# Kernel optimization log

Hardware: AMD Instinct MI355X
Metric: run time of the kernel (lower is better)

The kernel has to match this reference:

```python
"""Two consecutive layers of a hybrid parallel-head-group backbone for a diffusion / flow-matching generator over latent tokens.

Inputs:
  x      (BATCH, SEQ, D_MODEL)      noisy latent tokens (flattened GRID_W-wide latent grid)
  c      (BATCH, D_MODEL)           per-sample conditioning (timestep + pooled condition)
  ctx    (BATCH, CTX_LEN, D_MODEL)  context tokens, an un-noised prefix passing through the same layers
  c_ctx  (D_MODEL,)                 learned constant modulation vector for context tokens
  per-layer weights stacked over DEPTH (see setup_inputs)
Output:
  (BATCH, SEQ, D_MODEL) latent stream after DEPTH layers.

Each layer: adaLN modulation (shift, scale, gate) -> one combined input projection whose columns are
partitioned among three head groups [short gated conv | differential attention with 2-D axial rotary |
multi-scale pooling], each with its own SiLU gate path -> concatenation -> one output projection ->
DeepNorm post-LayerNorm residual x <- LN(alpha * x + gate * out).
"""
import math
import jax, jax.numpy as jnp
from jax import lax
import numpy as np

D_MODEL = 2048
BATCH = 4
SEQ = 4096
DEPTH = 2

GRID_W = 64
CTX_LEN = 256
D_MIX = D_MODEL
D_CONV = D_MIX // 4
D_ATTN = D_MIX // 2
D_POOL = D_MIX // 4
N_HEADS = 8
V_DIM = D_ATTN // N_HEADS
QK_DIM = V_DIM // 2
ATTN_SCALE = QK_DIM ** -0.5
Q_BLOCK = 128
CONV_W = 3
POOL_WINDOWS = (2, 4, 8, 16)
N_POOL_GROUPS = 4
POOL_GROUP = D_POOL // N_POOL_GROUPS
ROPE_THETA = 10000.0
LN_EPS = 1e-5
RMS_EPS = 1e-5
DEEPNORM_ALPHA = (2 * DEPTH) ** 0.25
DEEPNORM_BETA = (8 * DEPTH) ** -0.25
SPLIT_SIZES = (D_CONV, D_CONV, D_CONV, D_CONV, D_ATTN, D_ATTN, D_ATTN, D_ATTN, D_POOL, D_POOL)
SPLIT_POINTS = tuple(int(s) for s in np.cumsum(SPLIT_SIZES)[:-1])
D_IN = sum(SPLIT_SIZES)
ATT_K_OFF = 4 * D_CONV + D_ATTN
ATT_V_END = 4 * D_CONV + 3 * D_ATTN


def _layernorm(x, g, b):
    xf = x.astype(jnp.float32)
    mu = jnp.mean(xf, axis=-1, keepdims=True)
    var = jnp.mean(jnp.square(xf - mu), axis=-1, keepdims=True)
    return ((xf - mu) * lax.rsqrt(var + LN_EPS) * g + b).astype(x.dtype)


def _qk_heads(t):
    return t.reshape(t.shape[0], t.shape[1], N_HEADS, 2, QK_DIM)


def _v_heads(t):
    return t.reshape(t.shape[0], t.shape[1], N_HEADS, V_DIM)


def _rope_axial(x, rows, cols):
    half = QK_DIM // 2
    n = half // 2
    inv = ROPE_THETA ** (-jnp.arange(n, dtype=jnp.float32) / n)

    def rot(v, pos):
        ang = pos.astype(jnp.float32)[:, None] * inv
        cos = jnp.cos(ang)[None, :, None, None, :]
        sin = jnp.sin(ang)[None, :, None, None, :]
        v1, v2 = v[..., :n], v[..., n:]
        return jnp.concatenate([v1 * cos - v2 * sin, v1 * sin + v2 * cos], axis=-1)

    xf = x.astype(jnp.float32)
    return jnp.concatenate([rot(xf[..., :half], rows), rot(xf[..., half:], cols)], axis=-1).astype(x.dtype)


def _diff_attn(qb, k_all, v_all, lam):
    s = jnp.einsum('bqhid,bkhid->bhiqk', qb.astype(jnp.float32) * ATTN_SCALE, k_all.astype(jnp.float32))
    p = jax.nn.softmax(s, axis=-1)
    a = p[:, :, 0] - lam * p[:, :, 1]
    return jnp.einsum('bhqk,bkhe->bqhe', a.astype(v_all.dtype), v_all)


def _diff_subln(o, g, lam_init):
    of = o.astype(jnp.float32)
    y = of * lax.rsqrt(jnp.mean(jnp.square(of), axis=-1, keepdims=True) + RMS_EPS) * g * (1.0 - lam_init)
    return y.reshape(o.shape[0], o.shape[1], D_ATTN).astype(o.dtype)


def _short_conv(u, b_gate, c_gate, g, w):
    v = c_gate * u
    T = u.shape[1]
    vp = jnp.pad(v, ((0, 0), (1, 1), (0, 0)))
    y = vp[:, :T] * w[0] + vp[:, 1:T + 1] * w[1] + vp[:, 2:] * w[2]
    return jax.nn.silu(g) * (b_gate * y)


def _multiscale_pool(u, g, pool_w_l, pool_scale_l):
    B, T, _ = u.shape
    ug = u.reshape(B, T, N_POOL_GROUPS, POOL_GROUP).astype(jnp.float32)
    csum = jnp.concatenate([jnp.zeros_like(ug[:, :1]), jnp.cumsum(ug, axis=1)], axis=1)
    t = jnp.arange(T)
    diffs = []
    for gi, w in enumerate(POOL_WINDOWS):
        lo = jnp.clip(t - w // 2, 0, T)
        hi = jnp.clip(t + w - w // 2, 0, T)
        mean = (csum[:, hi, gi] - csum[:, lo, gi]) / (hi - lo).astype(jnp.float32)[None, :, None]
        diffs.append(mean - ug[:, :, gi])
    d = jnp.stack(diffs, axis=2).astype(u.dtype)
    y = jnp.einsum('btgc,gcd->btgd', d, pool_w_l).reshape(B, T, D_POOL) * pool_scale_l
    return jax.nn.silu(g) * y


def _mix_output(parts, att, lam_init, conv_w_l, subln_g_l, pool_w_l, pool_scale_l, w_out_l):
    cu, cb, cc, cg, _q, _k, _v, ag, pu, pg = parts
    y_conv = _short_conv(cu, cb, cc, cg, conv_w_l)
    y_attn = jax.nn.silu(ag) * _diff_subln(att, subln_g_l, lam_init)
    y_pool = _multiscale_pool(pu, pg, pool_w_l, pool_scale_l)
    return jnp.concatenate([y_conv, y_attn, y_pool], axis=-1) @ w_out_l


def setup_inputs(seed: int = 0) -> dict:
    key = jax.random.key(seed)
    ks = jax.random.split(key, 18)
    f32 = jnp.float32

    def nrm(k, shape, s):
        return s * jax.random.normal(k, shape, f32)

    return {
        'x': nrm(ks[0], (BATCH, SEQ, D_MODEL), 1.0),
        'c': nrm(ks[1], (BATCH, D_MODEL), 1.0),
        'ctx': nrm(ks[2], (BATCH, CTX_LEN, D_MODEL), 1.0),
        'c_ctx': nrm(ks[3], (D_MODEL,), 1.0),
        'w_mod': nrm(ks[4], (DEPTH, D_MODEL, 3 * D_MODEL), 0.5 * D_MODEL ** -0.5),
        'b_mod': nrm(ks[5], (DEPTH, 3 * D_MODEL), 0.02),
        'w_in': nrm(ks[6], (DEPTH, D_MODEL, D_IN), D_MODEL ** -0.5),
        'conv_w': nrm(ks[7], (DEPTH, CONV_W, D_CONV), CONV_W ** -0.5),
        'lam_q1': nrm(ks[8], (DEPTH, QK_DIM), 0.1),
        'lam_k1': nrm(ks[9], (DEPTH, QK_DIM), 0.1),
        'lam_q2': nrm(ks[10], (DEPTH, QK_DIM), 0.1),
        'lam_k2': nrm(ks[11], (DEPTH, QK_DIM), 0.1),
        'subln_g': 1.0 + nrm(ks[12], (DEPTH, V_DIM), 0.02),
        'pool_w': nrm(ks[13], (DEPTH, N_POOL_GROUPS, POOL_GROUP, POOL_GROUP), POOL_GROUP ** -0.5),
        'pool_scale': 1.0 + nrm(ks[14], (DEPTH, D_POOL), 0.02),
        'w_out': nrm(ks[15], (DEPTH, D_MIX, D_MODEL), DEEPNORM_BETA * D_MIX ** -0.5),
        'ln_g': 1.0 + nrm(ks[16], (DEPTH, D_MODEL), 0.02),
        'ln_b': nrm(ks[17], (DEPTH, D_MODEL), 0.02),
    }


def reference(x, c, ctx, c_ctx, w_mod, b_mod, w_in, conv_w, lam_q1, lam_k1, lam_q2, lam_k2,
              subln_g, pool_w, pool_scale, w_out, ln_g, ln_b):
    B, L, _ = x.shape
    ROWS = L // GRID_W
    rows = jnp.repeat(jnp.arange(ROWS, dtype=jnp.int32), GRID_W)
    cols = jnp.broadcast_to(jnp.arange(GRID_W, dtype=jnp.int32)[None, :], (ROWS, GRID_W)).reshape(-1)
    n_blk = L // Q_BLOCK
    xl, xc = x, ctx
    for l in range(DEPTH):
        last = l == DEPTH - 1
        sh_l, sc_l, g_l = jnp.split(jax.nn.silu(c) @ w_mod[l] + b_mod[l], 3, axis=-1)
        sh_c, sc_c, g_c = jnp.split(jax.nn.silu(c_ctx) @ w_mod[l] + b_mod[l], 3, axis=-1)
        hl = xl * (1.0 + sc_l[:, None, :]) + sh_l[:, None, :]
        hc = xc * (1.0 + sc_c) + sh_c
        lam_init = 0.8 - 0.6 * math.exp(-0.3 * l)
        lam = (jnp.exp(jnp.sum(lam_q1[l].astype(jnp.float32) * lam_k1[l].astype(jnp.float32)))
               - jnp.exp(jnp.sum(lam_q2[l].astype(jnp.float32) * lam_k2[l].astype(jnp.float32)))
               + lam_init)
        parts_l = jnp.split(hl @ w_in[l], SPLIT_POINTS, axis=-1)
        ql = _rope_axial(_qk_heads(parts_l[4]), rows, cols)
        kl = _rope_axial(_qk_heads(parts_l[5]), rows, cols)
        vl = _v_heads(parts_l[6])
        if last:
            kc, vc = jnp.split(hc @ w_in[l][:, ATT_K_OFF:ATT_V_END], 2, axis=-1)
            parts_c = None
        else:
            parts_c = jnp.split(hc @ w_in[l], SPLIT_POINTS, axis=-1)
            kc, vc = parts_c[5], parts_c[6]
        kc = _qk_heads(kc)
        vc = _v_heads(vc)
        k_all = jnp.concatenate([kc, kl], axis=1)
        v_all = jnp.concatenate([vc, vl], axis=1)
        q_blocks = ql.reshape(B, n_blk, Q_BLOCK, N_HEADS, 2, QK_DIM).swapaxes(0, 1)
        att_l = lax.map(lambda qb: _diff_attn(qb, k_all, v_all, lam), q_blocks)
        att_l = att_l.swapaxes(0, 1).reshape(B, L, N_HEADS, V_DIM)
        out_l = _mix_output(parts_l, att_l, lam_init, conv_w[l], subln_g[l], pool_w[l], pool_scale[l], w_out[l])
        xl_new = _layernorm(DEEPNORM_ALPHA * xl + g_l[:, None, :] * out_l, ln_g[l], ln_b[l])
        if not last:
            att_c = _diff_attn(_qk_heads(parts_c[4]), kc, vc, lam)
            out_c = _mix_output(parts_c, att_c, lam_init, conv_w[l], subln_g[l], pool_w[l], pool_scale[l], w_out[l])
            xc = _layernorm(DEEPNORM_ALPHA * xc + g_c * out_c, ln_g[l], ln_b[l])
        xl = xl_new
    return xl
```

## Files before the change

### kernel.hip

```cpp
#include <hip/hip_runtime.h>
#include <hip/hip_cooperative_groups.h>
#include <cstdio>
#include <cstdint>
namespace cg = cooperative_groups;
__device__ __forceinline__ int otid() { int t = threadIdx.x; asm volatile("" : "+v"(t)); return t; }
namespace pg8 {
#define PG8_LAS __attribute__((address_space(3)))
typedef unsigned short bf16_t;
typedef short bf16x8 __attribute__((ext_vector_type(8)));
typedef float f32x4 __attribute__((ext_vector_type(4)));
typedef unsigned u32x4 __attribute__((ext_vector_type(4)));
constexpr int BM = 256, BK = 64, HALF = 128, HTB = HALF * BK * 2  , STAGE_BYTES = 8 * HTB, NXCD = 8, WGM = 8;

__host__ __device__ __forceinline__ int lds_byte(int r, int c) { const int st = (r >> 4) * 2 + (c >> 5), rr = r & 15, cc = c & 31, ob = rr * 64 + cc * 2; return st * 1024 + (ob ^ (((ob >> 9) & 1) << 5)); }
__host__ __device__ __forceinline__ void stage_rc(int b, int& R, int& C) { const int st = b / 1024, sb = b % 1024, swz = sb ^ (((sb >> 9) & 1) << 5); R = (st >> 1) * 16 + swz / 64; C = (st & 1) * 32 + (swz % 64) / 2; }
__host__ __device__ __forceinline__ int perm32(int rho) { const int n = rho >> 4, i = rho & 15; return 8 * (i >> 2) + 4 * n + (i & 3); }

struct Unit { int pm, pn; };
struct Gemm { const bf16_t* A; const bf16_t* Bt; int M, N, K; };

struct StaticOrder {
    int nM, nN, nwg, G, c;
    __host__ __device__ void init(int M, int N, int G_, int c_) { nM = M / BM; nN = N / BM; nwg = nM * nN; G = G_; c = c_; }
    __host__ __device__ bool next(int i, Unit& u) const {
        const long L = (long)i * G + c; if (L >= nwg) return false;
        int wgid = (int)L; { const int q = nwg / NXCD, r = nwg % NXCD, xcd = wgid % NXCD, off = wgid / NXCD; wgid = (xcd < r ? xcd * (q + 1) : r * (q + 1) + (xcd - r) * q) + off; }
        const int nig = WGM * nN, gid = wgid / nig, fm = gid * WGM, gsz = (nM - fm) < WGM ? (nM - fm) : WGM;
        u.pm = fm + ((wgid % nig) % gsz); u.pn = (wgid % nig) / gsz; return true;
    }
    __device__ __forceinline__ void a_ready(const Unit&) const {}
    __device__ __forceinline__ void done(const Unit&) const {}
};

__device__ __forceinline__ unsigned cvt_pk_bf16(float lo, float hi) { unsigned r; asm volatile("v_cvt_pk_bf16_f32 %0, %1, %2" : "=v"(r) : "v"(lo), "v"(hi)); return r; }

template <class Epi, class Sched, bool ALIGN_EPI = false, bool SP2 = false>
__device__ __forceinline__ void gemm_phase(PG8_LAS unsigned char* lds, const Gemm g, const Sched& S, const Epi& E) {
    const int tid = otid(), wid = __builtin_amdgcn_readfirstlane(tid >> 6), lane = tid & 63, wr = wid >> 2, wc = wid & 3, fr = lane & 15, fq = lane >> 4;
    const int K = g.K, nt = K / BK;
    unsigned voffA[2], voffB[2];
#pragma unroll
    for (int i = 0; i < 2; ++i) { int R, C; stage_rc(tid * 16 + i * 8192, R, C); const int Rb = Epi::PERM ? ((R & ~31) + perm32(R & 31)) : R;
        voffA[i] = (unsigned)(R * K + C) * 2u; voffB[i] = (unsigned)(Rb * K + C) * 2u; }
    const size_t kstep = (size_t)(BK * 2);
    const size_t hstep = (size_t)HALF * K * 2;
    const size_t tstep = 2 * hstep;
    const unsigned ldsw = (unsigned)wid * 1024u;
    const int aoff = lds_byte(wr * 64 + fr, fq * 8), boff = lds_byte(wc * 32 + fr, fq * 8);
#define PG8_SA(b, h) (((b) * 2 + (h)) * HTB)
#define PG8_SB(b, h) ((4 + (b) * 2 + (h)) * HTB)
#define PG8_STAGE(bufoff, gbase, voff) do { _Pragma("unroll") for (int _i = 0; _i < 2; ++_i) \
        __builtin_amdgcn_global_load_lds((const unsigned*)((const char*)(gbase) + (voff)[_i]), (PG8_LAS unsigned*)(lds + (bufoff) + ldsw + _i * 8192), 16, 0, 0); } while (0)
#define PG8_LDA(dst, b, h) do { _Pragma("unroll") for (int m = 0; m < 4; ++m) _Pragma("unroll") for (int k = 0; k < 2; ++k) dst[m][k] = *(const PG8_LAS bf16x8*)(lds + PG8_SA(b, h) + aoff + m * 2048 + k * 1024); } while (0)
#define PG8_LDB(dst, b, h) do { _Pragma("unroll") for (int n = 0; n < 2; ++n) _Pragma("unroll") for (int k = 0; k < 2; ++k) dst[n][k] = *(const PG8_LAS bf16x8*)(lds + PG8_SB(b, h) + boff + n * 2048 + k * 1024); } while (0)
#define PG8_MMA(ai, bj, At, Bt) do { __builtin_amdgcn_s_setprio(1); _Pragma("unroll") for (int m = 0; m < 4; ++m) _Pragma("unroll") for (int n = 0; n < 2; ++n) _Pragma("unroll") for (int k = 0; k < 2; ++k) \
        acc[ai][bj][m][n] = __builtin_amdgcn_mfma_f32_16x16x32_bf16(Bt[n][k], At[m][k], acc[ai][bj][m][n], 0, 0, 0); __builtin_amdgcn_s_setprio(0); } while (0)
#define PG8_WAIT_V(n) asm volatile("s_waitcnt vmcnt(" #n ")" ::: "memory")
#define PG8_WAIT_L(n) asm volatile("s_waitcnt lgkmcnt(" #n ")" ::: "memory")
#define PG8_BAR __builtin_amdgcn_s_barrier()
#define PG8_SCHED __builtin_amdgcn_sched_barrier(0)
    Unit cur, nxt; int ui = 0;
    if (!S.next(0, cur)) return;
    f32x4 acc[2][2][4][2];
#pragma unroll
    for (int a = 0; a < 2; ++a)
#pragma unroll
        for (int b = 0; b < 2; ++b)
#pragma unroll
            for (int m = 0; m < 4; ++m)
#pragma unroll
                for (int n = 0; n < 2; ++n) acc[a][b][m][n] = (f32x4){0.f, 0.f, 0.f, 0.f};
    bf16x8 At[4][2], B0[2][2], B1[2][2];
    const char* cA = (const char*)g.A + (size_t)cur.pm * tstep; const char* cB = (const char*)g.Bt + (size_t)cur.pn * tstep;
    S.a_ready(cur);
    if constexpr (SP2) {
        PG8_STAGE(PG8_SB(0, 0), cB, voffB); PG8_STAGE(PG8_SB(0, 1), cB + hstep, voffB); PG8_STAGE(PG8_SA(0, 0), cA, voffA); PG8_STAGE(PG8_SA(0, 1), cA + hstep, voffA);
        if (wr == 1) PG8_BAR;
        PG8_WAIT_V(2); PG8_BAR;
        PG8_STAGE(PG8_SB(1, 0), cB + kstep, voffB); PG8_STAGE(PG8_SA(1, 0), cA + kstep, voffA); PG8_STAGE(PG8_SB(1, 1), cB + hstep + kstep, voffB);
        PG8_WAIT_V(6); PG8_BAR;
    } else {
        PG8_STAGE(PG8_SB(0, 0), cB, voffB); PG8_STAGE(PG8_SA(0, 0), cA, voffA); PG8_STAGE(PG8_SB(0, 1), cB + hstep, voffB); PG8_STAGE(PG8_SA(0, 1), cA + hstep, voffA);
        if (wr == 1) PG8_BAR;
        PG8_WAIT_V(4); PG8_BAR;
        PG8_STAGE(PG8_SB(1, 0), cB + kstep, voffB); PG8_STAGE(PG8_SA(1, 0), cA + kstep, voffA); PG8_STAGE(PG8_SB(1, 1), cB + hstep + kstep, voffB);
        PG8_WAIT_V(6); PG8_BAR;
    }
    for (;;) {
        const bool has_next = S.next(ui + 1, nxt);
        const char* nA = has_next ? (const char*)g.A + (size_t)nxt.pm * tstep : cA; const char* nB = has_next ? (const char*)g.Bt + (size_t)nxt.pn * tstep : cB;
        for (int t = 0; t < nt; t += 2) {
            const bool last = (t == nt - 2);
            const char* a1 = cA + (size_t)(t + 1) * kstep;
            const char* a2 = last ? nA : cA + (size_t)(t + 2) * kstep; const char* b2 = last ? nB : cB + (size_t)(t + 2) * kstep;
            const char* a3 = a2 + kstep; const char* b3 = b2 + kstep;
            if (last && has_next) S.a_ready(nxt);
            if constexpr (SP2) {
            PG8_LDB(B0, 0, 0); PG8_LDB(B1, 0, 1); PG8_SCHED; PG8_LDA(At, 0, 0); PG8_STAGE(PG8_SA(1, 1), a1 + hstep, voffA);
            PG8_WAIT_V(8); PG8_WAIT_L(0); PG8_BAR; PG8_MMA(0, 0, At, B0); PG8_MMA(0, 1, At, B1); PG8_BAR; PG8_SCHED;
            PG8_LDA(At, 0, 1); PG8_STAGE(PG8_SB(0, 0), b2, voffB); PG8_STAGE(PG8_SB(0, 1), b2 + hstep, voffB); PG8_STAGE(PG8_SA(0, 0), a2, voffA);
            PG8_WAIT_V(8); PG8_WAIT_L(0); PG8_BAR; PG8_MMA(1, 0, At, B0); PG8_MMA(1, 1, At, B1); PG8_BAR; PG8_SCHED;
            PG8_LDB(B0, 1, 0); PG8_LDB(B1, 1, 1); PG8_SCHED; PG8_LDA(At, 1, 0); PG8_STAGE(PG8_SA(0, 1), a2 + hstep, voffA);
            PG8_WAIT_V(8); PG8_WAIT_L(0); PG8_BAR; PG8_MMA(0, 0, At, B0); PG8_MMA(0, 1, At, B1); PG8_BAR; PG8_SCHED;
            PG8_LDA(At, 1, 1); PG8_STAGE(PG8_SB(1, 0), b3, voffB); PG8_STAGE(PG8_SB(1, 1), b3 + hstep, voffB); PG8_STAGE(PG8_SA(1, 0), a3, voffA);
            PG8_WAIT_V(8); PG8_WAIT_L(0); PG8_BAR; PG8_MMA(1, 0, At, B0); PG8_MMA(1, 1, At, B1); PG8_BAR; PG8_SCHED;
            } else {
            PG8_LDB(B0, 0, 0); PG8_SCHED; PG8_LDA(At, 0, 0); PG8_STAGE(PG8_SA(1, 1), a1 + hstep, voffA);
            PG8_WAIT_L(8); PG8_BAR; PG8_WAIT_L(0); PG8_MMA(0, 0, At, B0); PG8_BAR; PG8_SCHED;
            PG8_LDB(B1, 0, 1); PG8_STAGE(PG8_SB(0, 0), b2, voffB);
            PG8_BAR; PG8_WAIT_L(0); PG8_MMA(0, 1, At, B1); PG8_BAR;
            PG8_LDA(At, 0, 1); PG8_STAGE(PG8_SA(0, 0), a2, voffA);
            PG8_BAR; PG8_WAIT_L(0); PG8_MMA(1, 0, At, B0); PG8_BAR; PG8_SCHED;
            PG8_STAGE(PG8_SB(0, 1), b2 + hstep, voffB);
            PG8_WAIT_V(6); PG8_BAR; PG8_MMA(1, 1, At, B1); PG8_BAR;
            PG8_LDB(B0, 1, 0); PG8_SCHED; PG8_LDA(At, 1, 0); PG8_STAGE(PG8_SA(0, 1), a2 + hstep, voffA);
            PG8_WAIT_L(8); PG8_BAR; PG8_WAIT_L(0); PG8_MMA(0, 0, At, B0); PG8_BAR; PG8_SCHED;
            PG8_LDB(B1, 1, 1); PG8_STAGE(PG8_SB(1, 0), b3, voffB);
            PG8_BAR; PG8_WAIT_L(0); PG8_MMA(0, 1, At, B1); PG8_BAR;
            PG8_LDA(At, 1, 1); PG8_STAGE(PG8_SA(1, 0), a3, voffA);
            PG8_BAR; PG8_WAIT_L(0); PG8_MMA(1, 0, At, B0); PG8_BAR; PG8_SCHED;
            PG8_STAGE(PG8_SB(1, 1), b3 + hstep, voffB);
            PG8_WAIT_V(6); PG8_BAR; PG8_MMA(1, 1, At, B1); PG8_BAR;
            }
        }
        if constexpr (ALIGN_EPI) { if (wr == 0) PG8_BAR; }
        if constexpr (!Epi::AFTER_DRAIN) { E(acc, cur, wr, wc, fr, fq); S.done(cur); }
        if (!has_next) break;
#pragma unroll
        for (int a = 0; a < 2; ++a)
#pragma unroll
            for (int b = 0; b < 2; ++b)
#pragma unroll
                for (int m = 0; m < 4; ++m)
#pragma unroll
                    for (int n = 0; n < 2; ++n) acc[a][b][m][n] = (f32x4){0.f, 0.f, 0.f, 0.f};
        cur = nxt; cA = nA; cB = nB; ++ui;
        if constexpr (ALIGN_EPI) { if (wr == 1) PG8_BAR; }
    }
    PG8_WAIT_V(0);
    if constexpr (!ALIGN_EPI) { if (wr == 0) PG8_BAR; }
    PG8_BAR;
    if constexpr (Epi::AFTER_DRAIN) { E.fused(acc, cur, wr, wc, fr, fq, lds, wid, lane); S.done(cur); }
#undef PG8_SA
#undef PG8_SB
#undef PG8_STAGE
#undef PG8_LDA
#undef PG8_LDB
#undef PG8_MMA
#undef PG8_WAIT_V
#undef PG8_WAIT_L
#undef PG8_BAR
#undef PG8_SCHED
}
}

using pg8::bf16_t; using pg8::bf16x8; using pg8::f32x4; using pg8::u32x4;
typedef float f32x16 __attribute__((ext_vector_type(16)));
typedef short s16x4 __attribute__((ext_vector_type(4)));
typedef unsigned u32x2 __attribute__((ext_vector_type(2)));
#define LAS __attribute__((address_space(3)))

constexpr int DM = 2048, NB = 4, SEQ = 4096, CTXL = 256, NLAT = NB * SEQ, NCTX = NB * CTXL, MROWS = NLAT + NCTX, DIN = 7168;
constexpr int C_Q = 2048, C_K = 3072, C_V = 4096, C_AG = 5120, C_PU = 6144, C_PG = 6656;
constexpr float LN_EPS = 1e-5f, RMS_EPS = 1e-5f;
constexpr float ALPHA = 1.4142135623730951f;
constexpr float QSCALE = 0.125f * 1.4426950408889634f;
constexpr int NTHREADS = 512;
constexpr int LDS_BYTES = 131072 + 1024;

constexpr size_t OFF_WTIN = 1u << 20;
constexpr size_t OFF_WTOUT = OFF_WTIN + (size_t)2 * DIN * DM * 2;
constexpr size_t OFF_PWT = OFF_WTOUT + (size_t)2 * DM * DM * 2;
constexpr size_t OFF_MODP = OFF_PWT + 262144;
constexpr size_t OFF_MODF = OFF_MODP + 983040;
constexpr size_t OFF_ROPE = OFF_MODF + 245760;
constexpr size_t OFF_HY = OFF_ROPE + 8192;
constexpr size_t OFF_P = OFF_HY + (size_t)MROWS * DM * 2;
constexpr size_t OFF_ZC = OFF_P + (size_t)MROWS * DIN * 2;
constexpr size_t OFF_O1 = OFF_ZC + (size_t)NCTX * DM * 4;
constexpr size_t WS_END = OFF_O1 + (size_t)256 * 256 * 128 * 4;

struct Params {
    const float *x, *c, *ctx, *c_ctx, *w_mod, *b_mod, *w_in, *conv_w, *lq1, *lk1, *lq2, *lk2, *subln_g, *pool_w, *pool_scale, *w_out, *ln_g, *ln_b;
    float* out; unsigned char* ws;
};

__device__ __forceinline__ float silu_f(float v) { return v / (1.f + __expf(-v)); }
__device__ __forceinline__ float bf2f(unsigned short b) { return __uint_as_float(((unsigned)b) << 16); }
__device__ __forceinline__ float bflo(unsigned w) { return __uint_as_float(w << 16); }
__device__ __forceinline__ float bfhi(unsigned w) { return __uint_as_float(w & 0xffff0000u); }
__device__ __forceinline__ unsigned pk2(float lo, float hi) { return pg8::cvt_pk_bf16(lo, hi); }
__device__ __forceinline__ float wave_sum(float v) {
#pragma unroll
    for (int o = 32; o >= 1; o >>= 1) v += __shfl_xor(v, o);
    return v;
}

__device__ __forceinline__ int rope_src(int j) { const int part = j >> 5, jj = j & 31; return part * 32 + (jj & 1) * 16 + (jj >> 1); }

__device__ __forceinline__ void transpose_tile(const float* __restrict__ src, int K, int N, bf16_t* __restrict__ dst, int k0, int n0, bool permq, LAS float* tile) {
    const int tid = otid();
    { const int r = tid >> 4, c4 = (tid & 15) * 4;
#pragma unroll
      for (int i = 0; i < 2; ++i) { const int k = r + 32 * i; const f32x4 v = *(const f32x4*)(src + (size_t)(k0 + k) * N + n0 + c4);
          tile[k * 65 + c4 + 0] = v[0]; tile[k * 65 + c4 + 1] = v[1]; tile[k * 65 + c4 + 2] = v[2]; tile[k * 65 + c4 + 3] = v[3]; } }
    __syncthreads();
    { const int n = tid >> 3, kc = (tid & 7) * 8; const int ns = permq ? rope_src(n) : n;
      float f[8];
#pragma unroll
      for (int j = 0; j < 8; ++j) f[j] = tile[(kc + j) * 65 + ns];
      u32x4 w; w.x = pk2(f[0], f[1]); w.y = pk2(f[2], f[3]); w.z = pk2(f[4], f[5]); w.w = pk2(f[6], f[7]);
      *(u32x4*)(dst + (size_t)(n0 + n) * K + k0 + kc) = w; }
    __syncthreads();
}

__device__ __forceinline__ void gemv_item(const Params& p, int item, LAS float* lds) {
    const int l = item / 192, rem = item % 192, kq = rem / 48, cgp = rem % 48, tid = threadIdx.x;
    LAS float* s = lds; LAS float* red = lds + 2560;
    float* MODP = (float*)(p.ws + OFF_MODP);
#pragma unroll
    for (int r = 0; r < 5; ++r) { const int k = kq * 512 + tid; const float v = (r < 4) ? p.c[r * DM + k] : p.c_ctx[k]; s[r * 512 + tid] = silu_f(v); }
    __syncthreads();
    const int kl = tid >> 5, c4 = tid & 31;
    const float* W = p.w_mod + (size_t)l * DM * 6144 + (size_t)(kq * 512) * 6144 + cgp * 128 + c4 * 4;
    f32x4 acc[5];
#pragma unroll
    for (int r = 0; r < 5; ++r) acc[r] = (f32x4){0.f, 0.f, 0.f, 0.f};
#pragma unroll 4
    for (int i = 0; i < 32; ++i) { const int k = kl + 16 * i; const f32x4 w = *(const f32x4*)(W + (size_t)k * 6144);
#pragma unroll
        for (int r = 0; r < 5; ++r) { const float sv = s[r * 512 + k]; acc[r] += w * sv; } }
#pragma unroll
    for (int r = 0; r < 5; ++r) { LAS float* q = red + (kl * 5 + r) * 128 + c4 * 4; q[0] = acc[r][0]; q[1] = acc[r][1]; q[2] = acc[r][2]; q[3] = acc[r][3]; }
    __syncthreads();
    for (int o = tid; o < 640; o += NTHREADS) { const int r = o >> 7, cc = o & 127; float sum = 0.f;
#pragma unroll
        for (int k2 = 0; k2 < 16; ++k2) sum += red[(k2 * 5 + r) * 128 + cc];
        MODP[(size_t)((l * 4 + kq) * 5 + r) * 6144 + cgp * 128 + cc] = sum; }
    __syncthreads();
}

constexpr int N_GEMV = 384, N_TIN = 3584, N_TOUT = 1024, N_TPOOL = 32;
constexpr int IT_TIN = N_GEMV, IT_TOUT = IT_TIN + 2 * N_TIN, IT_TPOOL = IT_TOUT + 2 * N_TOUT, IT_ROPE = IT_TPOOL + N_TPOOL, N_ITEMS0 = IT_ROPE + 1;

__device__ __forceinline__ void phase0(const Params& p, LAS unsigned char* lds) {
    LAS float* fl = (LAS float*)lds;
    for (int it = blockIdx.x; it < N_ITEMS0; it += gridDim.x) {
        if (it < IT_TIN) gemv_item(p, it, fl);
        else if (it < IT_TOUT) { const int q = it - IT_TIN, l = q / N_TIN, t = q % N_TIN, tk = t / 112, tn = t % 112;
            transpose_tile(p.w_in + (size_t)l * DM * DIN, DM, DIN, (bf16_t*)(p.ws + OFF_WTIN) + (size_t)l * DIN * DM, tk * 64, tn * 64, (tn * 64 >= C_Q && tn * 64 < C_V), fl); }
        else if (it < IT_TPOOL) { const int q = it - IT_TOUT, l = q / N_TOUT, t = q % N_TOUT, tk = t / 32, tn = t % 32;
            transpose_tile(p.w_out + (size_t)l * DM * DM, DM, DM, (bf16_t*)(p.ws + OFF_WTOUT) + (size_t)l * DM * DM, tk * 64, tn * 64, false, fl); }
        else if (it < IT_ROPE) { const int q = it - IT_TPOOL, mtx = q >> 2, tk = (q >> 1) & 1, tn = q & 1;
            transpose_tile(p.pool_w + (size_t)mtx * 128 * 128, 128, 128, (bf16_t*)(p.ws + OFF_PWT) + (size_t)mtx * 128 * 128, tk * 64, tn * 64, false, fl); }
        else { float* rope = (float*)(p.ws + OFF_ROPE);
            for (int e = otid(); e < 1024; e += NTHREADS) { const int pos = e >> 4, i = e & 15;
                const float inv = exp2f(-(float)i * 0.830482023721841f);
                const float ang = (float)pos * inv; float sn, cs; sincosf(ang, &sn, &cs);
                rope[2 * e] = cs; rope[2 * e + 1] = sn; } }
    }
}

__device__ __forceinline__ void phase_mod0(const Params& p) {
    const int tid = otid(), G = gridDim.x, blk = blockIdx.x;
    const float* MODP = (const float*)(p.ws + OFF_MODP); float* MODF = (float*)(p.ws + OFF_MODF);
    bf16_t* H = (bf16_t*)(p.ws + OFF_HY);
    for (int idx = blk * NTHREADS + tid; idx < 2 * 5 * 6144; idx += G * NTHREADS) {
        const int l = idx / 30720, rem = idx % 30720, r = rem / 6144, n = rem % 6144; float v = p.b_mod[l * 6144 + n];
#pragma unroll
        for (int kq = 0; kq < 4; ++kq) v += MODP[(size_t)((l * 4 + kq) * 5 + r) * 6144 + n];
        MODF[idx] = v; }
    const int per = (MROWS + G - 1) / G; int r0 = blk * per, r1 = r0 + per; if (r1 > MROWS) r1 = MROWS;
    const int col = 4 * tid;
    while (r0 < r1) {
        const int b = r0 < NLAT ? r0 / SEQ : 4; int rend = r0 < NLAT ? (b + 1) * SEQ : MROWS; if (rend > r1) rend = r1;
        f32x4 sh = *(const f32x4*)(p.b_mod + col), sc = *(const f32x4*)(p.b_mod + 2048 + col);
#pragma unroll
        for (int kq = 0; kq < 4; ++kq) { sh += *(const f32x4*)(MODP + (size_t)(kq * 5 + b) * 6144 + col); sc += *(const f32x4*)(MODP + (size_t)(kq * 5 + b) * 6144 + 2048 + col); }
        sc += 1.f;
#pragma unroll 4
        for (int row = r0; row < rend; ++row) {
            const float* src = row < NLAT ? p.x + (size_t)row * DM : p.ctx + (size_t)(row - NLAT) * DM;
            const f32x4 v = *(const f32x4*)(src + col); const f32x4 h = v * sc + sh;
            u32x2 w; w.x = pk2(h[0], h[1]); w.y = pk2(h[2], h[3]); *(u32x2*)(H + (size_t)row * DM + col) = w; }
        r0 = rend;
    }
}

struct OrderX {
    pg8::StaticOrder base; int nextra, epm0, epn0, epnn;
    __device__ __forceinline__ bool next(int i, pg8::Unit& u) const {
        const long L = (long)i * base.G + base.c; if (L < base.nwg) return base.next(i, u);
        const int e = (int)(L - base.nwg); if (e >= nextra) return false; u.pm = epm0 + e / epnn; u.pn = epn0 + e % epnn; return true; }
    __device__ __forceinline__ void a_ready(const pg8::Unit&) const {}
    __device__ __forceinline__ void done(const pg8::Unit&) const {}
};

struct EpiIn {
    static constexpr bool PERM = true, AFTER_DRAIN = false;
    bf16_t* P; const float* rope;
    __device__ __forceinline__ void operator()(const f32x4 (&acc)[2][2][4][2], const pg8::Unit& u, int wr, int wc, int fr, int fq) const {
        const bool isq = (u.pn >= 8 && u.pn < 12), isk = (u.pn >= 12 && u.pn < 16);
        const bool dorope = (isq || isk) && (u.pm < 64);
        const float qs = isq ? QSCALE : 1.f;
#pragma unroll
        for (int ai = 0; ai < 2; ++ai)
#pragma unroll
            for (int m = 0; m < 4; ++m) {
                const int row = u.pm * 256 + ai * 128 + wr * 64 + m * 16 + fr; const int t = row & 4095, prow = t >> 6, pcol = t & 63;
#pragma unroll
                for (int bj = 0; bj < 2; ++bj) {
                    const int col0 = u.pn * 256 + bj * 128 + wc * 32 + 8 * fq;
                    f32x4 v0 = acc[ai][bj][m][0], v1 = acc[ai][bj][m][1];
                    if (dorope) { const int part = (col0 >> 5) & 1, i0 = (col0 & 31) >> 1, pos = part ? pcol : prow; const float* rp = rope + (pos * 16 + i0) * 2;
                        const f32x4 c0 = *(const f32x4*)rp, c1 = *(const f32x4*)(rp + 4); float a, b;
                        a = v0[0]; b = v0[1]; v0[0] = a * c0[0] - b * c0[1]; v0[1] = a * c0[1] + b * c0[0];
                        a = v0[2]; b = v0[3]; v0[2] = a * c0[2] - b * c0[3]; v0[3] = a * c0[3] + b * c0[2];
                        a = v1[0]; b = v1[1]; v1[0] = a * c1[0] - b * c1[1]; v1[1] = a * c1[1] + b * c1[0];
                        a = v1[2]; b = v1[3]; v1[2] = a * c1[2] - b * c1[3]; v1[3] = a * c1[3] + b * c1[2]; }
                    v0 = v0 * qs; v1 = v1 * qs;
                    u32x4 w; w.x = pk2(v0[0], v0[1]); w.y = pk2(v0[2], v0[3]); w.z = pk2(v1[0], v1[1]); w.w = pk2(v1[2], v1[3]);
                    *(u32x4*)(P + (size_t)row * DIN + col0) = w; } }
    }
};

struct EpiOut {
    static constexpr bool PERM = true, AFTER_DRAIN = false;
    const float* xlat; const float* xctx; float* olat; float* octx; const float* gate;
    __device__ __forceinline__ void operator()(const f32x4 (&acc)[2][2][4][2], const pg8::Unit& u, int wr, int wc, int fr, int fq) const {
        const bool lat = u.pm < 64;
#pragma unroll
        for (int ai = 0; ai < 2; ++ai)
#pragma unroll
            for (int m = 0; m < 4; ++m) {
                const int row = u.pm * 256 + ai * 128 + wr * 64 + m * 16 + fr; const int b = lat ? (row >> 12) : 4;
                const float* xr = lat ? xlat + (size_t)row * DM : xctx + (size_t)(row - NLAT) * DM;
                float* orow = lat ? olat + (size_t)row * DM : octx + (size_t)(row - NLAT) * DM;
                const float* gr = gate + b * 6144;
#pragma unroll
                for (int bj = 0; bj < 2; ++bj) {
                    const int col0 = u.pn * 256 + bj * 128 + wc * 32 + 8 * fq;
                    const f32x4 g0 = *(const f32x4*)(gr + col0), g1 = *(const f32x4*)(gr + col0 + 4);
                    const f32x4 x0 = *(const f32x4*)(xr + col0), x1 = *(const f32x4*)(xr + col0 + 4);
                    const f32x4 z0 = x0 * ALPHA + g0 * acc[ai][bj][m][0], z1 = x1 * ALPHA + g1 * acc[ai][bj][m][1];
                    *(f32x4*)(orow + col0) = z0; *(f32x4*)(orow + col0 + 4) = z1; } }
    }
};

namespace att {
constexpr int SHM_V = 16384, SHM_K = 8192;
constexpr int LDS_V = 0, LDS_K = 2 * SHM_V, LDS_WS = LDS_K + 2 * SHM_K, LDS_TOTAL = LDS_WS + 8 * 64 * 4;
constexpr float THRL = 8.f;
#define KSW(row, chunk) ((row) * 128 + ((((chunk) ^ (((row) >> 1) & 7))) << 4))
#define SBAR() __builtin_amdgcn_sched_barrier(0)
__device__ __forceinline__ int crow(int r, int hi) { return (r & 3) + 8 * (r >> 2) + 4 * hi; }
__device__ __forceinline__ unsigned cvtpk(float lo, float hi) { unsigned r; asm volatile("v_cvt_pk_bf16_f32 %0, %1, %2" : "=v"(r) : "v"(lo), "v"(hi)); return r; }

__device__ __forceinline__ void partialSM(f32x16& p0, f32x16& p1, float& m_reg, float& alpha) {
    float pmax = p0[0];
#pragma unroll
    for (int r = 1; r < 16; ++r) pmax = fmaxf(pmax, p0[r]);
#pragma unroll
    for (int r = 0; r < 16; ++r) pmax = fmaxf(pmax, p1[r]);
    { auto rr = __builtin_amdgcn_permlane32_swap(__float_as_uint(pmax), __float_as_uint(pmax), false, false);
      pmax = fmaxf(__uint_as_float(rr[0]), __uint_as_float(rr[1])); }
    float mn;
    if (__builtin_expect(__all(pmax - m_reg <= THRL), 1)) { mn = m_reg; alpha = 1.f; }
    else { mn = fmaxf(m_reg, pmax); alpha = __builtin_amdgcn_exp2f(m_reg - mn); m_reg = mn; }
#pragma unroll
    for (int r = 0; r < 16; ++r) { p0[r] -= mn; p1[r] -= mn; }
#pragma unroll
    for (int r = 0; r < 16; ++r) p0[r] = __builtin_amdgcn_exp2f(p0[r]);
}
__device__ __forceinline__ void finishSM(f32x16& p0, f32x16& p1, float alpha, float& l_reg, bf16x8& pa0, bf16x8& pa1, bf16x8& pa2, bf16x8& pa3) {
#pragma unroll
    for (int r = 0; r < 16; ++r) p1[r] = __builtin_amdgcn_exp2f(p1[r]);
    float ps = 0;
#pragma unroll
    for (int r = 0; r < 16; ++r) ps += p0[r];
#pragma unroll
    for (int r = 0; r < 16; ++r) ps += p1[r];
    { auto rr = __builtin_amdgcn_permlane32_swap(__float_as_uint(ps), __float_as_uint(ps), false, false);
      ps = __uint_as_float(rr[0]) + __uint_as_float(rr[1]); }
    l_reg = l_reg * alpha + ps;
#define PK4(P, BASE, OUT) do { unsigned a0 = cvtpk(P[BASE + 0], P[BASE + 1]), a1 = cvtpk(P[BASE + 2], P[BASE + 3]);   \
    unsigned b0 = cvtpk(P[BASE + 4], P[BASE + 5]), b1 = cvtpk(P[BASE + 6], P[BASE + 7]);                              \
    auto r0 = __builtin_amdgcn_permlane32_swap(a0, b0, false, false); auto r1 = __builtin_amdgcn_permlane32_swap(a1, b1, false, false); \
    u32x4 w = {r0[0], r1[0], r0[1], r1[1]}; OUT = *reinterpret_cast<bf16x8*>(&w); } while (0)
    PK4(p0, 0, pa0); PK4(p0, 8, pa1); PK4(p1, 0, pa2); PK4(p1, 8, pa3);
#undef PK4
}
__device__ __forceinline__ void qkt(f32x16& p0, f32x16& p1, const LAS char* Ks, const bf16x8* qr, int r32, int hi) {
    p0 = f32x16{}; p1 = f32x16{};
#pragma unroll
    for (int d0 = 0; d0 < 4; ++d0) { const int ch = d0 * 2 + hi;
        bf16x8 b0 = *(const LAS bf16x8*)(Ks + KSW(r32, ch));
        bf16x8 b1 = *(const LAS bf16x8*)(Ks + KSW(32 + r32, ch));
        p0 = __builtin_amdgcn_mfma_f32_32x32x16_bf16(b0, qr[d0], p0, 0, 0, 0);
        p1 = __builtin_amdgcn_mfma_f32_32x32x16_bf16(b1, qr[d0], p1, 0, 0, 0); }
}
__device__ __forceinline__ int v_st(int k, int c) { const int kk = (k & ~0xC) | ((k & 4) << 1) | ((k & 8) >> 1); return ((kk >> 3) * 4 + (c >> 5)) * 512 + ((kk & 7) * 32 + (c & 31)) * 2; }
__device__ __forceinline__ int v_rd_base(int lane) { return ((lane & 3) << 3) | (((lane >> 2) & 3) << 6) | (((lane >> 4) & 1) << 5) | (((lane >> 5) & 1) << 8); }
constexpr int v_rd_off(int d0, int ks, int half) { return d0 * 512 + ks * 4096 + half * 2048; }
template <int OFF> __device__ __forceinline__ s16x4 tr_read(int vb) {
    s16x4 r; asm volatile("ds_read_b64_tr_b16 %0, %1 offset:%2" : "=&v"(r) : "v"(vb), "i"(OFF) : "memory"); return r;
}
template <int D0> __device__ __forceinline__ void pv_one(f32x16& od, int vb, bf16x8 pa0, bf16x8 pa1, bf16x8 pa2, bf16x8 pa3) {
    const s16x4 l0 = tr_read<v_rd_off(D0, 0, 0)>(vb), h0 = tr_read<v_rd_off(D0, 0, 1)>(vb), l1 = tr_read<v_rd_off(D0, 1, 0)>(vb), h1 = tr_read<v_rd_off(D0, 1, 1)>(vb);
    const s16x4 l2 = tr_read<v_rd_off(D0, 2, 0)>(vb), h2 = tr_read<v_rd_off(D0, 2, 1)>(vb), l3 = tr_read<v_rd_off(D0, 3, 0)>(vb), h3 = tr_read<v_rd_off(D0, 3, 1)>(vb);
    asm volatile("s_waitcnt lgkmcnt(0)" ::: "memory"); SBAR();
#define PK(L, H) (bf16x8){L[0], L[1], L[2], L[3], H[0], H[1], H[2], H[3]}
    od = __builtin_amdgcn_mfma_f32_32x32x16_bf16(pa0, PK(l0, h0), od, 0, 0, 0);
    od = __builtin_amdgcn_mfma_f32_32x32x16_bf16(pa1, PK(l1, h1), od, 0, 0, 0);
    od = __builtin_amdgcn_mfma_f32_32x32x16_bf16(pa2, PK(l2, h2), od, 0, 0, 0);
    od = __builtin_amdgcn_mfma_f32_32x32x16_bf16(pa3, PK(l3, h3), od, 0, 0, 0);
#undef PK
}
__device__ __forceinline__ void pv_d0(f32x16* o, int vb, bf16x8 pa0, bf16x8 pa1, bf16x8 pa2, bf16x8 pa3) {
    pv_one<0>(o[0], vb, pa0, pa1, pa2, pa3); pv_one<1>(o[1], vb, pa0, pa1, pa2, pa3); pv_one<2>(o[2], vb, pa0, pa1, pa2, pa3); pv_one<3>(o[3], vb, pa0, pa1, pa2, pa3);
}

__device__ __forceinline__ void attn_map(const bf16_t* __restrict__ Qw, const bf16_t* __restrict__ Kc, const bf16_t* __restrict__ Vc, int ctx_row0, int lat_row0, int nct, int NT,
                                         LAS char* lds, f32x16 (&o)[4], float& l_out) {
    const int tid = otid(), wid = tid >> 6, lane = tid & 63, r32 = lane & 31, hi = lane >> 5;
    LAS char* V_lds = lds + LDS_V; LAS char* K_lds = lds + LDS_K;
    LAS float* ws = (LAS float*)(lds + LDS_WS) + wid * 64; LAS float* al_l = ws + 32;
    float m_reg = -1e30f, l_reg = 0;
#pragma unroll
    for (int d = 0; d < 4; ++d) o[d] = f32x16{};
    bf16x8 qr[4];
#pragma unroll
    for (int d0 = 0; d0 < 4; ++d0) qr[d0] = *reinterpret_cast<const bf16x8*>(Qw + d0 * 16);
    const int sr = tid >> 4, sc = (tid & 15) * 8, vst0 = v_st(sr, sc), vst1 = v_st(32 + sr, sc);
    const int kr = tid >> 3, kc = tid & 7, kst = KSW(kr, kc);
    const int vb0 = (int)(uintptr_t)V_lds + v_rd_base(lane);
    struct { bf16x8 vs0, vs1, ks0; } sr_[2];
#define KROW(t) (((t) < nct) ? (ctx_row0 + (t) * 64) : (lat_row0 + ((t) - nct) * 64))
#define SLOAD(i, t) do { const long rb_ = KROW(t); sr_[i].vs0 = *reinterpret_cast<const bf16x8*>(Vc + (rb_ + sr) * DIN + sc); sr_[i].vs1 = *reinterpret_cast<const bf16x8*>(Vc + (rb_ + 32 + sr) * DIN + sc); \
    sr_[i].ks0 = *reinterpret_cast<const bf16x8*>(Kc + (rb_ + kr) * DIN + kc * 8); } while (0)
#define SWRITE(b, i) do { *(LAS bf16x8*)(V_lds + (b) * SHM_V + vst0) = sr_[i].vs0; *(LAS bf16x8*)(V_lds + (b) * SHM_V + vst1) = sr_[i].vs1; \
    *(LAS bf16x8*)(K_lds + (b) * SHM_K + kst) = sr_[i].ks0; } while (0)
#define SWAIT() asm volatile("s_waitcnt vmcnt(3)" ::: "memory")
#define RESC(a) do { if (__any((a) < 1.f)) { if (hi == 0) al_l[r32] = (a); asm volatile("s_waitcnt lgkmcnt(0)" ::: "memory"); \
    _Pragma("unroll") for (int d = 0; d < 4; ++d) _Pragma("unroll") for (int r = 0; r < 16; ++r) o[d][r] *= al_l[crow(r, hi)]; } } while (0)
    f32x16 pA0, pA1, pB0, pB1; float alA, alB; bf16x8 pa0, pa1, pa2, pa3;
    constexpr int SE = 0, SO = 1;
    __syncthreads();
    SLOAD(SE, 0); asm volatile("s_waitcnt vmcnt(0)" ::: "memory"); SWRITE(0, SE); __syncthreads();
    qkt(pA0, pA1, K_lds, qr, r32, hi); partialSM(pA0, pA1, m_reg, alA);
    SLOAD(SO, 1); if (2 < NT) SLOAD(SE, 2);
    SWAIT(); SWRITE(1, SO); __syncthreads();
    for (int j = 1; j + 1 < NT; j += 2) {
        SBAR(); qkt(pB0, pB1, K_lds + SHM_K, qr, r32, hi);
        finishSM(pA0, pA1, alA, l_reg, pa0, pa1, pa2, pa3); SBAR();
        SLOAD(SO, j + 2); SBAR();
        pv_d0(o, vb0, pa0, pa1, pa2, pa3); partialSM(pB0, pB1, m_reg, alB);
        __syncthreads(); SWAIT(); SWRITE(0, SE);
        RESC(alB); __syncthreads();
        SBAR(); qkt(pA0, pA1, K_lds, qr, r32, hi);
        finishSM(pB0, pB1, alB, l_reg, pa0, pa1, pa2, pa3); SBAR();
        if (j + 3 < NT) SLOAD(SE, j + 3); SBAR();
        pv_d0(o, vb0 + SHM_V, pa0, pa1, pa2, pa3); partialSM(pA0, pA1, m_reg, alA);
        __syncthreads(); SWAIT(); SWRITE(1, SO);
        RESC(alA); __syncthreads();
    }
    SBAR(); qkt(pB0, pB1, K_lds + SHM_K, qr, r32, hi);
    finishSM(pA0, pA1, alA, l_reg, pa0, pa1, pa2, pa3); SBAR();
    pv_d0(o, vb0, pa0, pa1, pa2, pa3); partialSM(pB0, pB1, m_reg, alB);
    __syncthreads(); RESC(alB);
    finishSM(pB0, pB1, alB, l_reg, pa0, pa1, pa2, pa3); SBAR();
    pv_d0(o, vb0 + SHM_V, pa0, pa1, pa2, pa3);
    l_out = l_reg;
#undef KROW
#undef SLOAD
#undef SWRITE
#undef SWAIT
#undef RESC
}

constexpr int LDS_OB = 0, LDS_OA = 65536, LDS_ATT_END = LDS_OA + 65536;
static_assert(LDS_TOTAL <= LDS_OA, "attention LDS map");
__device__ __forceinline__ void attn_unit(const Params& p, int l, int h, int qrow0, int ctx_row0, int lat_row0, int nct, int NT, float lam, float oml, LAS char* lds) {
    const int tid = otid(), wid = tid >> 6, lane = tid & 63, r32 = lane & 31, hi = lane >> 5;
    const bf16_t* P = (const bf16_t*)(p.ws + OFF_P); bf16_t* Y = (bf16_t*)(p.ws + OFF_HY);
    LAS float* li_l = (LAS float*)(lds + LDS_WS) + wid * 64;
    f32x16 o[4]; float l_reg;
#ifndef MPN
#define MPN 2
#endif
#pragma unroll
    for (int mp = 0; mp < MPN; ++mp) {
        const bf16_t* Qw = P + (size_t)(qrow0 + wid * 32 + r32) * DIN + C_Q + h * 128 + mp * 64 + hi * 8;
        attn_map(Qw, P + C_K + h * 128 + mp * 64, P + C_V + h * 128, ctx_row0, lat_row0, nct, NT, lds, o, l_reg);
        if (hi == 0) li_l[r32] = l_reg; asm volatile("s_waitcnt lgkmcnt(0)" ::: "memory");
        float rli[16];
#pragma unroll
        for (int r = 0; r < 16; ++r) rli[r] = __builtin_amdgcn_rcpf(li_l[crow(r, hi)]);
        if (mp == 1) __syncthreads();
        LAS bf16_t* ol = (LAS bf16_t*)(lds + (mp == 0 ? LDS_OA : LDS_OB)) + (wid * 32 + 4 * hi) * 128 + r32;
#pragma unroll
        for (int r = 0; r < 16; ++r)
#pragma unroll
            for (int d0 = 0; d0 < 4; ++d0) ol[((r & 3) + 8 * (r >> 2)) * 128 + d0 * 32] = (bf16_t)(cvtpk(o[d0][r] * rli[r], 0.f) & 0xffffu);
        if (mp == 1) {
            asm volatile("s_waitcnt lgkmcnt(0)" ::: "memory");
            int c4 = r32 * 4; asm volatile("" : "+v"(c4));
            const f32x4 g4 = *(const f32x4*)(p.subln_g + l * 128 + c4) * oml;
            const LAS bf16_t* A = (const LAS bf16_t*)(lds + LDS_OA) + (wid * 32 + hi) * 128 + c4;
            const LAS bf16_t* B = (const LAS bf16_t*)(lds + LDS_OB) + (wid * 32 + hi) * 128 + c4;
            const bf16_t* agp = P + (size_t)(qrow0 + wid * 32 + hi) * DIN + C_AG + h * 128 + c4;
            bf16_t* yp = Y + (size_t)(qrow0 + wid * 32 + hi) * DM + 512 + h * 128 + c4;
#pragma unroll 2
            for (int st = 0; st < 16; ++st) {
                const u32x2 av = *(const LAS u32x2*)(A + st * 256), bv = *(const LAS u32x2*)(B + st * 256);
                const u32x2 ag = *(const u32x2*)(agp + (size_t)(st * 2) * DIN);
                const float f0 = bflo(av.x) - lam * bflo(bv.x), f1 = bfhi(av.x) - lam * bfhi(bv.x), f2 = bflo(av.y) - lam * bflo(bv.y), f3 = bfhi(av.y) - lam * bfhi(bv.y);
                float ss = (f0 * f0 + f1 * f1) + (f2 * f2 + f3 * f3);
#pragma unroll
                for (int off = 1; off < 32; off <<= 1) ss += __shfl_xor(ss, off);
                const float rstd = __builtin_amdgcn_rsqf(ss * (1.f / 128.f) + RMS_EPS);
                const float y0 = f0 * rstd * g4[0] * silu_f(bflo(ag.x)), y1 = f1 * rstd * g4[1] * silu_f(bfhi(ag.x));
                const float y2 = f2 * rstd * g4[2] * silu_f(bflo(ag.y)), y3 = f3 * rstd * g4[3] * silu_f(bfhi(ag.y));
                u32x2 w; w.x = cvtpk(y0, y1); w.y = cvtpk(y2, y3);
                *(u32x2*)(yp + (size_t)(st * 2) * DM) = w;
            }
        }
    }
}
#undef KSW
#undef SBAR
}

__device__ __forceinline__ void seq_bounds(int R0, int& s0, int& s1) { if (R0 < NLAT) { s0 = R0 & ~(SEQ - 1); s1 = s0 + SEQ; } else { s0 = NLAT + ((R0 - NLAT) & ~(CTXL - 1)); s1 = s0 + CTXL; } }

__device__ __forceinline__ void conv_item(const Params& p, int l, int rt) {
    const int tid = otid(), cp = tid & 255, half = tid >> 8, R0 = rt * 64; int s0, s1; seq_bounds(R0, s0, s1);
    const bf16_t* P = (const bf16_t*)(p.ws + OFF_P); bf16_t* Y = (bf16_t*)(p.ws + OFF_HY);
    const float* cw = p.conv_w + l * 3 * 512 + 2 * cp;
    const float w00 = cw[0], w01 = cw[1], w10 = cw[512], w11 = cw[513], w20 = cw[1024], w21 = cw[1025];
    const int ra = R0 + half * 32;
#define LDU(row, sect) (*(const unsigned*)(P + (size_t)(row) * DIN + (sect) * 512 + 2 * cp))
    float vp0 = 0.f, vp1 = 0.f, vc0, vc1;
    if (ra - 1 >= s0) { const unsigned u = LDU(ra - 1, 0), c = LDU(ra - 1, 2); vp0 = bflo(u) * bflo(c); vp1 = bfhi(u) * bfhi(c); }
    { const unsigned u = LDU(ra, 0), c = LDU(ra, 2); vc0 = bflo(u) * bflo(c); vc1 = bfhi(u) * bfhi(c); }
#pragma unroll 4
    for (int i = 0; i < 32; ++i) { const int row = ra + i; float vn0 = 0.f, vn1 = 0.f;
        if (row + 1 < s1) { const unsigned u = LDU(row + 1, 0), c = LDU(row + 1, 2); vn0 = bflo(u) * bflo(c); vn1 = bfhi(u) * bfhi(c); }
        const unsigned bg = LDU(row, 1), gg = LDU(row, 3);
        const float y0 = silu_f(bflo(gg)) * bflo(bg) * (w00 * vp0 + w10 * vc0 + w20 * vn0);
        const float y1 = silu_f(bfhi(gg)) * bfhi(bg) * (w01 * vp1 + w11 * vc1 + w21 * vn1);
        *(unsigned*)(Y + (size_t)row * DM + 2 * cp) = pk2(y0, y1);
        vp0 = vc0; vp1 = vc1; vc0 = vn0; vc1 = vn1; }
#undef LDU
}

__device__ __forceinline__ void pool_item(const Params& p, int l, int rt, int g, LAS unsigned char* lds) {
    const int tid = otid(), R0 = rt * 64; int s0, s1; seq_bounds(R0, s0, s1);
    const bf16_t* P = (const bf16_t*)(p.ws + OFF_P); bf16_t* Y = (bf16_t*)(p.ws + OFF_HY);
    LAS bf16_t* dt = (LAS bf16_t*)lds;
    { const int cp = tid & 63, rg = tid >> 6, hw = 1 << g, t0 = R0 + rg * 8;
#define LDU(row) (*(const unsigned*)(P + (size_t)(row) * DIN + C_PU + g * 128 + 2 * cp))
      int lo = t0 - hw; if (lo < s0) lo = s0; int hi = t0 + hw; if (hi > s1) hi = s1;
      float a0 = 0.f, a1 = 0.f;
      for (int j = lo; j < hi; ++j) { const unsigned u = LDU(j); a0 += bflo(u); a1 += bfhi(u); }
#pragma unroll
      for (int i = 0; i < 8; ++i) { const int t = t0 + i; const int lo_t = (t - hw < s0) ? s0 : t - hw, hi_t = (t + hw > s1) ? s1 : t + hw;
          const float inv = 1.f / (float)(hi_t - lo_t); const unsigned u = LDU(t);
          *(LAS unsigned*)(dt + (rg * 8 + i) * 136 + 2 * cp) = pk2(a0 * inv - bflo(u), a1 * inv - bfhi(u));
          if (t + hw < s1) { const unsigned un = LDU(t + hw); a0 += bflo(un); a1 += bfhi(un); }
          if (t - hw >= s0) { const unsigned uo = LDU(t - hw); a0 -= bflo(uo); a1 -= bfhi(uo); } }
#undef LDU
    }
    __syncthreads();
    { const int wid = tid >> 6, lane = tid & 63, mt = wid & 3, nh = wid >> 2, fr = lane & 15, fq = lane >> 4;
      const bf16_t* PWT = (const bf16_t*)(p.ws + OFF_PWT) + (size_t)(l * 4 + g) * 128 * 128;
      f32x4 acc[4];
#pragma unroll
      for (int n = 0; n < 4; ++n) acc[n] = (f32x4){0.f, 0.f, 0.f, 0.f};
#pragma unroll
      for (int ks = 0; ks < 4; ++ks) { const bf16x8 a = *(const LAS bf16x8*)(dt + (mt * 16 + fr) * 136 + ks * 32 + fq * 8);
#pragma unroll
          for (int n = 0; n < 4; ++n) { const bf16x8 b = *(const bf16x8*)(PWT + (size_t)(nh * 64 + n * 16 + fr) * 128 + ks * 32 + fq * 8);
              acc[n] = __builtin_amdgcn_mfma_f32_16x16x32_bf16(a, b, acc[n], 0, 0, 0); } }
#pragma unroll
      for (int n = 0; n < 4; ++n)
#pragma unroll
          for (int j = 0; j < 4; ++j) { const int row = R0 + mt * 16 + 4 * fq + j, col = g * 128 + nh * 64 + n * 16 + fr;
              const float pg = bf2f(P[(size_t)row * DIN + C_PG + col]);
              const float y = silu_f(pg) * p.pool_scale[l * 512 + col] * acc[n][j];
              Y[(size_t)row * DM + 1536 + col] = (bf16_t)(pk2(y, 0.f) & 0xffffu); } }
    __syncthreads();
}

__device__ __forceinline__ void phase_mix(const Params& p, int l, LAS unsigned char* lds) {
    const int G = gridDim.x, blk = blockIdx.x, lane = otid() & 63;
    const float lam_init = (l == 0) ? 0.2f : 0.35550906759096935f;
    float lam;
    { const float a = p.lq1[l * 64 + lane] * p.lk1[l * 64 + lane], b = p.lq2[l * 64 + lane] * p.lk2[l * 64 + lane];
      lam = __expf(wave_sum(a)) - __expf(wave_sum(b)) + lam_init; }
    const int nrt = (l == 0) ? MROWS / 64 : NLAT / 64;
    const int n_conv = nrt, n_pool = nrt * 4, n_cattn = (l == 0) ? 32 : 0;
#ifndef NO_CONV
    for (int it = blk; it < n_conv; it += G) conv_item(p, l, it);
#endif
#ifndef NO_POOL
    for (int it = blk; it < n_pool; it += G) pool_item(p, l, it >> 2, it & 3, lds);
#endif
#ifndef NO_LATTN
    for (int u = blk; u < 512 + n_cattn; u += G) {
        int h, qrow0, crow0, lrow0, NT;
        if (u < 512) {
            int bh, qb;
            if (G == 256) { const int i = u >> 8, xcd = blk & 7, j = blk >> 3; bh = xcd * 4 + i * 2 + (j >> 4); qb = j & 15; }
            else { bh = u >> 4; qb = u & 15; }
            const int b = bh >> 3; h = bh & 7; qrow0 = b * SEQ + qb * 256; crow0 = NLAT + b * CTXL; lrow0 = b * SEQ; NT = 68;
        } else { const int q = u - 512, b = q >> 3; h = q & 7; qrow0 = NLAT + b * CTXL; crow0 = qrow0; lrow0 = qrow0; NT = 4; }
        att::attn_unit(p, l, h, qrow0, crow0, lrow0, 4, NT, lam, 1.f - lam_init, (LAS char*)lds);
    }
#endif
    __syncthreads();
}

__device__ __forceinline__ void phase_ln(const Params& p, int l, bool final) {
    const int G = gridDim.x, tid = otid(), wid = tid >> 6, lane = tid & 63;
    const int nrows = final ? NLAT : MROWS;
    const float* MODF = (const float*)(p.ws + OFF_MODF); bf16_t* H = (bf16_t*)(p.ws + OFF_HY);
    const float* lg = p.ln_g + l * DM; const float* lb = p.ln_b + l * DM;
    for (int row = blockIdx.x * 8 + wid; row < nrows; row += G * 8) {
        const bool lat = row < NLAT;
        float* src = lat ? p.out + (size_t)row * DM : (float*)(p.ws + OFF_ZC) + (size_t)(row - NLAT) * DM;
        f32x4 v[8]; float s = 0.f;
#pragma unroll
        for (int i = 0; i < 8; ++i) { v[i] = *(const f32x4*)(src + (i * 64 + lane) * 4); s += (v[i][0] + v[i][1]) + (v[i][2] + v[i][3]); }
        const float mean = wave_sum(s) * (1.f / DM); float q = 0.f;
#pragma unroll
        for (int i = 0; i < 8; ++i) { const f32x4 d = v[i] - mean; q += (d[0] * d[0] + d[1] * d[1]) + (d[2] * d[2] + d[3] * d[3]); }
        const float rstd = __builtin_amdgcn_rsqf(wave_sum(q) * (1.f / DM) + LN_EPS);
        const int b = lat ? (row >> 12) : 4;
#pragma unroll
        for (int i = 0; i < 8; ++i) { const int col = (i * 64 + lane) * 4;
            const f32x4 xn = (v[i] - mean) * rstd * *(const f32x4*)(lg + col) + *(const f32x4*)(lb + col);
            if (lat) *(f32x4*)(src + col) = xn;
            if (!final) { const f32x4 sh = *(const f32x4*)(MODF + (size_t)(5 + b) * 6144 + col), sc = *(const f32x4*)(MODF + (size_t)(5 + b) * 6144 + 2048 + col);
                const f32x4 h = xn * (sc + 1.f) + sh; u32x2 w; w.x = pk2(h[0], h[1]); w.y = pk2(h[2], h[3]); *(u32x2*)(H + (size_t)row * DM + col) = w; } }
    }
}

__global__ void __launch_bounds__(NTHREADS, 2) hybrid_fwd(Params p) {
    extern __shared__ __attribute__((aligned(16))) unsigned char lds_g[];
    LAS unsigned char* lds = (LAS unsigned char*)lds_g;
    cg::grid_group grid = cg::this_grid();
    const int G = gridDim.x;

#ifndef PH_MASK
#define PH_MASK 0xFF
#endif
    if constexpr (PH_MASK & 1) phase0(p, lds);
    grid.sync();
    if constexpr (PH_MASK & 2) phase_mod0(p);
    grid.sync();
#pragma unroll 1
    for (int l = 0; l < 2; ++l) {
        if constexpr (PH_MASK & 4) {
            pg8::Gemm g{(const bf16_t*)(p.ws + OFF_HY), (const bf16_t*)(p.ws + OFF_WTIN) + (size_t)l * DIN * DM, (l == 0) ? MROWS : NLAT, DIN, DM};
            OrderX S; S.base.init((l == 0) ? MROWS : NLAT, DIN, G, (int)blockIdx.x); S.nextra = (l == 0) ? 0 : 32; S.epm0 = 64; S.epn0 = 12; S.epnn = 8;
            EpiIn E{(bf16_t*)(p.ws + OFF_P), (const float*)(p.ws + OFF_ROPE)};
            pg8::gemm_phase<EpiIn, OrderX, true, true>(lds, g, S, E);
        }
        grid.sync();
        if constexpr (PH_MASK & 8) phase_mix(p, l, lds);
        grid.sync();
        if constexpr (PH_MASK & 16) {
            pg8::Gemm g{(const bf16_t*)(p.ws + OFF_HY), (const bf16_t*)(p.ws + OFF_WTOUT) + (size_t)l * DM * DM, (l == 0) ? MROWS : NLAT, DM, DM};
            OrderX S; S.base.init((l == 0) ? MROWS : NLAT, DM, G, (int)blockIdx.x); S.nextra = 0; S.epm0 = 0; S.epn0 = 0; S.epnn = 1;
            EpiOut E{(l == 0) ? p.x : p.out, p.ctx, p.out, (float*)(p.ws + OFF_ZC), (const float*)(p.ws + OFF_MODF) + (size_t)l * 5 * 6144 + 4096};
            pg8::gemm_phase<EpiOut, OrderX, true, true>(lds, g, S, E);
        }
        grid.sync();
        if constexpr (PH_MASK & 32) phase_ln(p, l, l == 1);
        if (l == 0) grid.sync();
    }
}

extern "C" void kernel_launch(void* const* d_in, const int* in_sizes, int n_in, void* d_out, int out_size, void* d_ws, size_t ws_size, hipStream_t stream) {
    static int grid_blocks = 0;
    if (grid_blocks == 0) {
        if (n_in != 18 || in_sizes[0] != NLAT * DM || out_size != NLAT * DM || ws_size < WS_END) {
            fprintf(stderr, "kernel_launch: shape/workspace mismatch: n_in %d in0 %d out %d ws %zu (need %zu)\n", n_in, n_in > 0 ? in_sizes[0] : -1, out_size, ws_size, (size_t)WS_END); grid_blocks = -1; return; }
        int dev = 0, cus = 0, per_cu = 0;
        hipGetDevice(&dev); hipDeviceGetAttribute(&cus, hipDeviceAttributeMultiprocessorCount, dev);
        if (hipFuncSetAttribute((const void*)hybrid_fwd, hipFuncAttributeMaxDynamicSharedMemorySize, LDS_BYTES) != hipSuccess) { fprintf(stderr, "kernel_launch: hipFuncSetAttribute failed\n"); grid_blocks = -1; return; }
        if (hipOccupancyMaxActiveBlocksPerMultiprocessor(&per_cu, (const void*)hybrid_fwd, NTHREADS, LDS_BYTES) != hipSuccess || per_cu < 1) { fprintf(stderr, "kernel_launch: occupancy query gave %d\n", per_cu); per_cu = 1; }
        (void)hipGetLastError();
        grid_blocks = cus * 1;
        if (grid_blocks > 256) grid_blocks = 256;
    }
    if (grid_blocks < 0) return;
    Params p{};
    p.x = (const float*)d_in[0]; p.c = (const float*)d_in[1]; p.ctx = (const float*)d_in[2]; p.c_ctx = (const float*)d_in[3]; p.w_mod = (const float*)d_in[4]; p.b_mod = (const float*)d_in[5];
    p.w_in = (const float*)d_in[6]; p.conv_w = (const float*)d_in[7]; p.lq1 = (const float*)d_in[8]; p.lk1 = (const float*)d_in[9]; p.lq2 = (const float*)d_in[10]; p.lk2 = (const float*)d_in[11];
    p.subln_g = (const float*)d_in[12]; p.pool_w = (const float*)d_in[13]; p.pool_scale = (const float*)d_in[14]; p.w_out = (const float*)d_in[15]; p.ln_g = (const float*)d_in[16]; p.ln_b = (const float*)d_in[17];
    p.out = (float*)d_out; p.ws = (unsigned char*)d_ws;
    void* args[] = {&p};
    const hipError_t e = hipLaunchCooperativeKernel((const void*)hybrid_fwd, dim3(grid_blocks), dim3(NTHREADS), args, LDS_BYTES, stream);
    if (e != hipSuccess) fprintf(stderr, "kernel_launch: cooperative launch failed: %s (grid %d)\n", hipGetErrorString(e), grid_blocks);
}
```

Baseline: 3.046 ms.

## Use direct global-to-LDS triple-buffered K/V loads and lazy-max softmax in attention

The attention inner loop now moves K/V tiles with global_load_lds DMA into three LDS slots, using one wait-plus-barrier per step instead of register staging and two syncthreads. Softmax fixes the running max from the first tile and only rescales when the row sum overflows a threshold. PV reads are software-pipelined across the four d0 groups. The conv path is vectorised to 8 channels per thread, and the pool path stages its rows in LDS. The cost is more LDS for the extra slot and a numerically different rescaling scheme, and probe variants are added behind ifdefs.

```diff
diff --git a/kernel.hip b/kernel.hip
--- a/kernel.hip
+++ b/kernel.hip
@@ -166,7 +166,7 @@
 constexpr float ALPHA = 1.4142135623730951f;
 constexpr float QSCALE = 0.125f * 1.4426950408889634f;
 constexpr int NTHREADS = 512;
-constexpr int LDS_BYTES = 131072 + 1024;
+constexpr int LDS_BYTES = 147456 + 1024;
 
 constexpr size_t OFF_WTIN = 1u << 20;
 constexpr size_t OFF_WTOUT = OFF_WTIN + (size_t)2 * DIN * DM * 2;
@@ -348,33 +348,34 @@
 };
 
 namespace att {
-constexpr int SHM_V = 16384, SHM_K = 8192;
-constexpr int LDS_V = 0, LDS_K = 2 * SHM_V, LDS_WS = LDS_K + 2 * SHM_K, LDS_TOTAL = LDS_WS + 8 * 64 * 4;
+constexpr int SHM_V = 16384, SHM_K = 8192, NSLOT = 3;
+constexpr int LDS_K = 0, LDS_V = NSLOT * SHM_K, LDS_WS = LDS_V + NSLOT * SHM_V, LDS_TOTAL = LDS_WS + 8 * 64 * 4;
 constexpr float THRL = 8.f;
 #define KSW(row, chunk) ((row) * 128 + ((((chunk) ^ (((row) >> 1) & 7))) << 4))
 #define SBAR() __builtin_amdgcn_sched_barrier(0)
 __device__ __forceinline__ int crow(int r, int hi) { return (r & 3) + 8 * (r >> 2) + 4 * hi; }
 __device__ __forceinline__ unsigned cvtpk(float lo, float hi) { unsigned r; asm volatile("v_cvt_pk_bf16_f32 %0, %1, %2" : "=v"(r) : "v"(lo), "v"(hi)); return r; }
 
-__device__ __forceinline__ void partialSM(f32x16& p0, f32x16& p1, float& m_reg, float& alpha) {
-    float pmax = p0[0];
-#pragma unroll
-    for (int r = 1; r < 16; ++r) pmax = fmaxf(pmax, p0[r]);
-#pragma unroll
-    for (int r = 0; r < 16; ++r) pmax = fmaxf(pmax, p1[r]);
-    { auto rr = __builtin_amdgcn_permlane32_swap(__float_as_uint(pmax), __float_as_uint(pmax), false, false);
-      pmax = fmaxf(__uint_as_float(rr[0]), __uint_as_float(rr[1])); }
-    float mn;
-    if (__builtin_expect(__all(pmax - m_reg <= THRL), 1)) { mn = m_reg; alpha = 1.f; }
-    else { mn = fmaxf(m_reg, pmax); alpha = __builtin_amdgcn_exp2f(m_reg - mn); m_reg = mn; }
-#pragma unroll
-    for (int r = 0; r < 16; ++r) { p0[r] -= mn; p1[r] -= mn; }
-#pragma unroll
-    for (int r = 0; r < 16; ++r) p0[r] = __builtin_amdgcn_exp2f(p0[r]);
-}
-__device__ __forceinline__ void finishSM(f32x16& p0, f32x16& p1, float alpha, float& l_reg, bf16x8& pa0, bf16x8& pa1, bf16x8& pa2, bf16x8& pa3) {
-#pragma unroll
-    for (int r = 0; r < 16; ++r) p1[r] = __builtin_amdgcn_exp2f(p1[r]);
+__device__ __forceinline__ float max3f(float a, float b, float c) { float r; asm("v_max3_f32 %0, %1, %2, %3" : "=v"(r) : "v"(a), "v"(b), "v"(c)); return r; }
+template <bool FIRST, int VAR = 0>
+__device__ __forceinline__ void partialSM(f32x16& p0, f32x16& p1, float& mref) {
+    if (FIRST) {
+        float pmax = max3f(p0[0], p0[1], p1[0]); pmax = max3f(pmax, p1[1], p0[2]);
+#pragma unroll
+        for (int r = 2; r < 16; r += 2) { pmax = max3f(pmax, p1[r], p1[r + 1]); if (r + 2 < 16) pmax = max3f(pmax, p0[r + 1], p0[r + 2]); else pmax = fmaxf(pmax, p0[r + 1]); }
+        { auto rr = __builtin_amdgcn_permlane32_swap(__float_as_uint(pmax), __float_as_uint(pmax), false, false);
+          pmax = fmaxf(__uint_as_float(rr[0]), __uint_as_float(rr[1])); }
+        mref = pmax;
+    }
+    const float mn = mref;
+#pragma unroll
+    for (int r = 0; r < 16; ++r) p0[r] = (VAR & 1) ? (p0[r] - mn) * 0.001f : __builtin_amdgcn_exp2f(p0[r] - mn);
+}
+template <int VAR = 0>
+__device__ __forceinline__ float finishSM(f32x16& p0, f32x16& p1, float& mref, float& l_reg, bf16x8& pa0, bf16x8& pa1, bf16x8& pa2, bf16x8& pa3) {
+    const float mn = mref;
+#pragma unroll
+    for (int r = 0; r < 16; ++r) p1[r] = (VAR & 1) ? (p1[r] - mn) * 0.001f : __builtin_amdgcn_exp2f(p1[r] - mn);
     float ps = 0;
 #pragma unroll
     for (int r = 0; r < 16; ++r) ps += p0[r];
@@ -382,22 +383,29 @@
     for (int r = 0; r < 16; ++r) ps += p1[r];
     { auto rr = __builtin_amdgcn_permlane32_swap(__float_as_uint(ps), __float_as_uint(ps), false, false);
       ps = __uint_as_float(rr[0]) + __uint_as_float(rr[1]); }
-    l_reg = l_reg * alpha + ps;
+    float f = 1.f;
+    if (__builtin_expect(__any(ps > 16777216.f), 0)) {
+        if (ps > 16777216.f) { const int e = ((__float_as_uint(ps) >> 23) & 0xff) - 127; f = __uint_as_float((unsigned)(127 - e) << 23); mref += (float)e; }
+#pragma unroll
+        for (int r = 0; r < 16; ++r) { p0[r] *= f; p1[r] *= f; }
+        ps *= f; l_reg *= f;
+    }
+    l_reg += ps;
 #define PK4(P, BASE, OUT) do { unsigned a0 = cvtpk(P[BASE + 0], P[BASE + 1]), a1 = cvtpk(P[BASE + 2], P[BASE + 3]);   \
     unsigned b0 = cvtpk(P[BASE + 4], P[BASE + 5]), b1 = cvtpk(P[BASE + 6], P[BASE + 7]);                              \
     auto r0 = __builtin_amdgcn_permlane32_swap(a0, b0, false, false); auto r1 = __builtin_amdgcn_permlane32_swap(a1, b1, false, false); \
     u32x4 w = {r0[0], r1[0], r0[1], r1[1]}; OUT = *reinterpret_cast<bf16x8*>(&w); } while (0)
     PK4(p0, 0, pa0); PK4(p0, 8, pa1); PK4(p1, 0, pa2); PK4(p1, 8, pa3);
 #undef PK4
+    return f;
 }
 __device__ __forceinline__ void qkt(f32x16& p0, f32x16& p1, const LAS char* Ks, const bf16x8* qr, int r32, int hi) {
-    p0 = f32x16{}; p1 = f32x16{};
 #pragma unroll
     for (int d0 = 0; d0 < 4; ++d0) { const int ch = d0 * 2 + hi;
         bf16x8 b0 = *(const LAS bf16x8*)(Ks + KSW(r32, ch));
         bf16x8 b1 = *(const LAS bf16x8*)(Ks + KSW(32 + r32, ch));
-        p0 = __builtin_amdgcn_mfma_f32_32x32x16_bf16(b0, qr[d0], p0, 0, 0, 0);
-        p1 = __builtin_amdgcn_mfma_f32_32x32x16_bf16(b1, qr[d0], p1, 0, 0, 0); }
+        if (d0 == 0) { p0 = __builtin_amdgcn_mfma_f32_32x32x16_bf16(b0, qr[0], f32x16{}, 0, 0, 0); p1 = __builtin_amdgcn_mfma_f32_32x32x16_bf16(b1, qr[0], f32x16{}, 0, 0, 0); }
+        else { p0 = __builtin_amdgcn_mfma_f32_32x32x16_bf16(b0, qr[d0], p0, 0, 0, 0); p1 = __builtin_amdgcn_mfma_f32_32x32x16_bf16(b1, qr[d0], p1, 0, 0, 0); } }
 }
 __device__ __forceinline__ int v_st(int k, int c) { const int kk = (k & ~0xC) | ((k & 4) << 1) | ((k & 8) >> 1); return ((kk >> 3) * 4 + (c >> 5)) * 512 + ((kk & 7) * 32 + (c & 31)) * 2; }
 __device__ __forceinline__ int v_rd_base(int lane) { return ((lane & 3) << 3) | (((lane >> 2) & 3) << 6) | (((lane >> 4) & 1) << 5) | (((lane >> 5) & 1) << 8); }
@@ -405,84 +413,83 @@
 template <int OFF> __device__ __forceinline__ s16x4 tr_read(int vb) {
     s16x4 r; asm volatile("ds_read_b64_tr_b16 %0, %1 offset:%2" : "=&v"(r) : "v"(vb), "i"(OFF) : "memory"); return r;
 }
-template <int D0> __device__ __forceinline__ void pv_one(f32x16& od, int vb, bf16x8 pa0, bf16x8 pa1, bf16x8 pa2, bf16x8 pa3) {
-    const s16x4 l0 = tr_read<v_rd_off(D0, 0, 0)>(vb), h0 = tr_read<v_rd_off(D0, 0, 1)>(vb), l1 = tr_read<v_rd_off(D0, 1, 0)>(vb), h1 = tr_read<v_rd_off(D0, 1, 1)>(vb);
-    const s16x4 l2 = tr_read<v_rd_off(D0, 2, 0)>(vb), h2 = tr_read<v_rd_off(D0, 2, 1)>(vb), l3 = tr_read<v_rd_off(D0, 3, 0)>(vb), h3 = tr_read<v_rd_off(D0, 3, 1)>(vb);
-    asm volatile("s_waitcnt lgkmcnt(0)" ::: "memory"); SBAR();
-#define PK(L, H) (bf16x8){L[0], L[1], L[2], L[3], H[0], H[1], H[2], H[3]}
-    od = __builtin_amdgcn_mfma_f32_32x32x16_bf16(pa0, PK(l0, h0), od, 0, 0, 0);
-    od = __builtin_amdgcn_mfma_f32_32x32x16_bf16(pa1, PK(l1, h1), od, 0, 0, 0);
-    od = __builtin_amdgcn_mfma_f32_32x32x16_bf16(pa2, PK(l2, h2), od, 0, 0, 0);
-    od = __builtin_amdgcn_mfma_f32_32x32x16_bf16(pa3, PK(l3, h3), od, 0, 0, 0);
-#undef PK
-}
+#define RD8(D0, X) const s16x4 X##0 = tr_read<v_rd_off(D0, 0, 0)>(vb), X##1 = tr_read<v_rd_off(D0, 0, 1)>(vb), X##2 = tr_read<v_rd_off(D0, 1, 0)>(vb), X##3 = tr_read<v_rd_off(D0, 1, 1)>(vb), \
+    X##4 = tr_read<v_rd_off(D0, 2, 0)>(vb), X##5 = tr_read<v_rd_off(D0, 2, 1)>(vb), X##6 = tr_read<v_rd_off(D0, 3, 0)>(vb), X##7 = tr_read<v_rd_off(D0, 3, 1)>(vb)
+#define WDEP(N, X) s16x4 X##w0 = X##0, X##w1 = X##1, X##w2 = X##2, X##w3 = X##3, X##w4 = X##4, X##w5 = X##5, X##w6 = X##6, X##w7 = X##7; \
+    asm volatile("s_waitcnt lgkmcnt(" #N ")" : "+v"(X##w0), "+v"(X##w1), "+v"(X##w2), "+v"(X##w3), "+v"(X##w4), "+v"(X##w5), "+v"(X##w6), "+v"(X##w7) :: "memory")
+#define PKV(L, H) (bf16x8){L[0], L[1], L[2], L[3], H[0], H[1], H[2], H[3]}
+#define MM4(od, X) od = __builtin_amdgcn_mfma_f32_32x32x16_bf16(pa0, PKV(X##w0, X##w1), od, 0, 0, 0); od = __builtin_amdgcn_mfma_f32_32x32x16_bf16(pa1, PKV(X##w2, X##w3), od, 0, 0, 0); \
+    od = __builtin_amdgcn_mfma_f32_32x32x16_bf16(pa2, PKV(X##w4, X##w5), od, 0, 0, 0); od = __builtin_amdgcn_mfma_f32_32x32x16_bf16(pa3, PKV(X##w6, X##w7), od, 0, 0, 0)
 __device__ __forceinline__ void pv_d0(f32x16* o, int vb, bf16x8 pa0, bf16x8 pa1, bf16x8 pa2, bf16x8 pa3) {
-    pv_one<0>(o[0], vb, pa0, pa1, pa2, pa3); pv_one<1>(o[1], vb, pa0, pa1, pa2, pa3); pv_one<2>(o[2], vb, pa0, pa1, pa2, pa3); pv_one<3>(o[3], vb, pa0, pa1, pa2, pa3);
-}
-
+    RD8(0, a);
+    RD8(1, b); WDEP(8, a); MM4(o[0], a);
+    RD8(2, c); WDEP(8, b); MM4(o[1], b);
+    RD8(3, d); WDEP(8, c); MM4(o[2], c);
+    WDEP(0, d); MM4(o[3], d);
+}
+#undef RD8
+#undef WDEP
+#undef PKV
+#undef MM4
+
+template <int VAR>
 __device__ __forceinline__ void attn_map(const bf16_t* __restrict__ Qw, const bf16_t* __restrict__ Kc, const bf16_t* __restrict__ Vc, int ctx_row0, int lat_row0, int nct, int NT,
                                          LAS char* lds, f32x16 (&o)[4], float& l_out) {
-    const int tid = otid(), wid = tid >> 6, lane = tid & 63, r32 = lane & 31, hi = lane >> 5;
+    const int tid = otid(), wid = __builtin_amdgcn_readfirstlane(tid >> 6), lane = tid & 63, r32 = lane & 31, hi = lane >> 5;
     LAS char* V_lds = lds + LDS_V; LAS char* K_lds = lds + LDS_K;
     LAS float* ws = (LAS float*)(lds + LDS_WS) + wid * 64; LAS float* al_l = ws + 32;
-    float m_reg = -1e30f, l_reg = 0;
+    float m_reg = 0.f, l_reg = 0;
 #pragma unroll
     for (int d = 0; d < 4; ++d) o[d] = f32x16{};
-    bf16x8 qr[4];
-#pragma unroll
-    for (int d0 = 0; d0 < 4; ++d0) qr[d0] = *reinterpret_cast<const bf16x8*>(Qw + d0 * 16);
-    const int sr = tid >> 4, sc = (tid & 15) * 8, vst0 = v_st(sr, sc), vst1 = v_st(32 + sr, sc);
-    const int kr = tid >> 3, kc = tid & 7, kst = KSW(kr, kc);
+    const int krow = wid * 8 + (lane >> 3), kchunk = (lane & 7) ^ ((krow >> 1) & 7);
+    const bf16_t* ksrc = Kc + (size_t)krow * DIN + kchunk * 8;
+    const int kk = wid * 8 + ((lane & 31) >> 2), kkey = (kk & ~0xC) | ((kk & 4) << 1) | ((kk & 8) >> 1);
+    const bf16_t* vsrc0 = Vc + (size_t)kkey * DIN + hi * 32 + (lane & 3) * 8;
     const int vb0 = (int)(uintptr_t)V_lds + v_rd_base(lane);
-    struct { bf16x8 vs0, vs1, ks0; } sr_[2];
 #define KROW(t) (((t) < nct) ? (ctx_row0 + (t) * 64) : (lat_row0 + ((t) - nct) * 64))
-#define SLOAD(i, t) do { const long rb_ = KROW(t); sr_[i].vs0 = *reinterpret_cast<const bf16x8*>(Vc + (rb_ + sr) * DIN + sc); sr_[i].vs1 = *reinterpret_cast<const bf16x8*>(Vc + (rb_ + 32 + sr) * DIN + sc); \
-    sr_[i].ks0 = *reinterpret_cast<const bf16x8*>(Kc + (rb_ + kr) * DIN + kc * 8); } while (0)
-#define SWRITE(b, i) do { *(LAS bf16x8*)(V_lds + (b) * SHM_V + vst0) = sr_[i].vs0; *(LAS bf16x8*)(V_lds + (b) * SHM_V + vst1) = sr_[i].vs1; \
-    *(LAS bf16x8*)(K_lds + (b) * SHM_K + kst) = sr_[i].ks0; } while (0)
-#define SWAIT() asm volatile("s_waitcnt vmcnt(3)" ::: "memory")
+#define DMA(t, slot) do { const size_t ro_ = (size_t)KROW(t) * DIN; \
+    __builtin_amdgcn_global_load_lds((const unsigned*)(ksrc + ro_), (LAS unsigned*)(K_lds + (slot) * SHM_K + wid * 1024), 16, 0, 0); \
+    __builtin_amdgcn_global_load_lds((const unsigned*)(vsrc0 + ro_), (LAS unsigned*)(V_lds + (slot) * SHM_V + wid * 2048), 16, 0, 0); \
+    __builtin_amdgcn_global_load_lds((const unsigned*)(vsrc0 + ro_ + 64), (LAS unsigned*)(V_lds + (slot) * SHM_V + wid * 2048 + 1024), 16, 0, 0); } while (0)
+#define WAIT_BAR(N) asm volatile("s_waitcnt vmcnt(" #N ") lgkmcnt(0)\n\ts_barrier" ::: "memory")
 #define RESC(a) do { if (__any((a) < 1.f)) { if (hi == 0) al_l[r32] = (a); asm volatile("s_waitcnt lgkmcnt(0)" ::: "memory"); \
     _Pragma("unroll") for (int d = 0; d < 4; ++d) _Pragma("unroll") for (int r = 0; r < 16; ++r) o[d][r] *= al_l[crow(r, hi)]; } } while (0)
-    f32x16 pA0, pA1, pB0, pB1; float alA, alB; bf16x8 pa0, pa1, pa2, pa3;
-    constexpr int SE = 0, SO = 1;
-    __syncthreads();
-    SLOAD(SE, 0); asm volatile("s_waitcnt vmcnt(0)" ::: "memory"); SWRITE(0, SE); __syncthreads();
-    qkt(pA0, pA1, K_lds, qr, r32, hi); partialSM(pA0, pA1, m_reg, alA);
-    SLOAD(SO, 1); if (2 < NT) SLOAD(SE, 2);
-    SWAIT(); SWRITE(1, SO); __syncthreads();
+#define STEP(C0, C1, alC, P0, P1, alP, t, GD) do { WAIT_BAR(0); \
+    if (GD && !(VAR & 2)) { DMA((t) + 1, sn); } SBAR(); \
+    qkt(C0, C1, K_lds + sc_ * SHM_K, qr, r32, hi); \
+    { const float f_ = finishSM<VAR>(P0, P1, m_reg, l_reg, pa0, pa1, pa2, pa3); RESC(f_); } SBAR(); \
+    if (!(VAR & 4)) pv_d0(o, vb0 + sp * SHM_V, pa0, pa1, pa2, pa3); partialSM<false, VAR>(C0, C1, m_reg); \
+    sp = sc_; sc_ = sn; sn = (sn == NSLOT - 1) ? 0 : sn + 1; } while (0)
+    f32x16 pA0, pA1, pB0, pB1; const float alA = 1.f, alB = 1.f; bf16x8 pa0, pa1, pa2, pa3; (void)alA; (void)alB;
+    WAIT_BAR(0);
+    bf16x8 qr[4];
+#pragma unroll
+    for (int d0 = 0; d0 < 4; ++d0) qr[d0] = *reinterpret_cast<const bf16x8*>(Qw + d0 * 16);
+    if (!(VAR & 2)) { DMA(0, 0); DMA(1, 1); }
+    WAIT_BAR(3);
+    qkt(pA0, pA1, K_lds, qr, r32, hi); partialSM<true, VAR>(pA0, pA1, m_reg);
+    int sp = 0, sc_ = 1, sn = 2;
     for (int j = 1; j + 1 < NT; j += 2) {
-        SBAR(); qkt(pB0, pB1, K_lds + SHM_K, qr, r32, hi);
-        finishSM(pA0, pA1, alA, l_reg, pa0, pa1, pa2, pa3); SBAR();
-        SLOAD(SO, j + 2); SBAR();
-        pv_d0(o, vb0, pa0, pa1, pa2, pa3); partialSM(pB0, pB1, m_reg, alB);
-        __syncthreads(); SWAIT(); SWRITE(0, SE);
-        RESC(alB); __syncthreads();
-        SBAR(); qkt(pA0, pA1, K_lds, qr, r32, hi);
-        finishSM(pB0, pB1, alB, l_reg, pa0, pa1, pa2, pa3); SBAR();
-        if (j + 3 < NT) SLOAD(SE, j + 3); SBAR();
-        pv_d0(o, vb0 + SHM_V, pa0, pa1, pa2, pa3); partialSM(pA0, pA1, m_reg, alA);
-        __syncthreads(); SWAIT(); SWRITE(1, SO);
-        RESC(alA); __syncthreads();
-    }
-    SBAR(); qkt(pB0, pB1, K_lds + SHM_K, qr, r32, hi);
-    finishSM(pA0, pA1, alA, l_reg, pa0, pa1, pa2, pa3); SBAR();
-    pv_d0(o, vb0, pa0, pa1, pa2, pa3); partialSM(pB0, pB1, m_reg, alB);
-    __syncthreads(); RESC(alB);
-    finishSM(pB0, pB1, alB, l_reg, pa0, pa1, pa2, pa3); SBAR();
-    pv_d0(o, vb0 + SHM_V, pa0, pa1, pa2, pa3);
+        STEP(pB0, pB1, alB, pA0, pA1, alA, j, true);
+        STEP(pA0, pA1, alA, pB0, pB1, alB, j + 1, true);
+    }
+    STEP(pB0, pB1, alB, pA0, pA1, alA, NT - 1, false);
+    { const float f_ = finishSM<VAR>(pB0, pB1, m_reg, l_reg, pa0, pa1, pa2, pa3); RESC(f_); } SBAR();
+    pv_d0(o, vb0 + sp * SHM_V, pa0, pa1, pa2, pa3);
     l_out = l_reg;
 #undef KROW
-#undef SLOAD
-#undef SWRITE
-#undef SWAIT
+#undef DMA
+#undef WAIT_BAR
 #undef RESC
-}
-
-constexpr int LDS_OB = 0, LDS_OA = 65536, LDS_ATT_END = LDS_OA + 65536;
+#undef STEP
+}
+
+constexpr int LDS_OB = 0, LDS_OA = 81920, LDS_ATT_END = LDS_OA + 65536;
 static_assert(LDS_TOTAL <= LDS_OA, "attention LDS map");
-__device__ __forceinline__ void attn_unit(const Params& p, int l, int h, int qrow0, int ctx_row0, int lat_row0, int nct, int NT, float lam, float oml, LAS char* lds) {
+template <int VAR = 0>
+__device__ __forceinline__ void attn_unit(const Params& p, int l, int h, int qrow0, int ctx_row0, int lat_row0, int nct, int NT, float lam, float oml, LAS char* lds, bf16_t* Y) {
     const int tid = otid(), wid = tid >> 6, lane = tid & 63, r32 = lane & 31, hi = lane >> 5;
-    const bf16_t* P = (const bf16_t*)(p.ws + OFF_P); bf16_t* Y = (bf16_t*)(p.ws + OFF_HY);
+    const bf16_t* P = (const bf16_t*)(p.ws + OFF_P);
     LAS float* li_l = (LAS float*)(lds + LDS_WS) + wid * 64;
     f32x16 o[4]; float l_reg;
 #ifndef MPN
@@ -491,7 +498,7 @@
 #pragma unroll
     for (int mp = 0; mp < MPN; ++mp) {
         const bf16_t* Qw = P + (size_t)(qrow0 + wid * 32 + r32) * DIN + C_Q + h * 128 + mp * 64 + hi * 8;
-        attn_map(Qw, P + C_K + h * 128 + mp * 64, P + C_V + h * 128, ctx_row0, lat_row0, nct, NT, lds, o, l_reg);
+        attn_map<VAR>(Qw, P + C_K + h * 128 + mp * 64, P + C_V + h * 128, ctx_row0, lat_row0, nct, NT, lds, o, l_reg);
         if (hi == 0) li_l[r32] = l_reg; asm volatile("s_waitcnt lgkmcnt(0)" ::: "memory");
         float rli[16];
 #pragma unroll
@@ -533,42 +540,62 @@
 
 __device__ __forceinline__ void seq_bounds(int R0, int& s0, int& s1) { if (R0 < NLAT) { s0 = R0 & ~(SEQ - 1); s1 = s0 + SEQ; } else { s0 = NLAT + ((R0 - NLAT) & ~(CTXL - 1)); s1 = s0 + CTXL; } }
 
+__device__ __forceinline__ void unpack8(const u32x4 w, float (&f)[8]) { f[0] = bflo(w.x); f[1] = bfhi(w.x); f[2] = bflo(w.y); f[3] = bfhi(w.y); f[4] = bflo(w.z); f[5] = bfhi(w.z); f[6] = bflo(w.w); f[7] = bfhi(w.w); }
+
 __device__ __forceinline__ void conv_item(const Params& p, int l, int rt) {
-    const int tid = otid(), cp = tid & 255, half = tid >> 8, R0 = rt * 64; int s0, s1; seq_bounds(R0, s0, s1);
+    const int tid = otid(), ch0 = (tid & 63) * 8, R0 = rt * 64, r0 = R0 + (tid >> 6) * 8; int s0, s1; seq_bounds(R0, s0, s1);
     const bf16_t* P = (const bf16_t*)(p.ws + OFF_P); bf16_t* Y = (bf16_t*)(p.ws + OFF_HY);
-    const float* cw = p.conv_w + l * 3 * 512 + 2 * cp;
-    const float w00 = cw[0], w01 = cw[1], w10 = cw[512], w11 = cw[513], w20 = cw[1024], w21 = cw[1025];
-    const int ra = R0 + half * 32;
-#define LDU(row, sect) (*(const unsigned*)(P + (size_t)(row) * DIN + (sect) * 512 + 2 * cp))
-    float vp0 = 0.f, vp1 = 0.f, vc0, vc1;
-    if (ra - 1 >= s0) { const unsigned u = LDU(ra - 1, 0), c = LDU(ra - 1, 2); vp0 = bflo(u) * bflo(c); vp1 = bfhi(u) * bfhi(c); }
-    { const unsigned u = LDU(ra, 0), c = LDU(ra, 2); vc0 = bflo(u) * bflo(c); vc1 = bfhi(u) * bfhi(c); }
-#pragma unroll 4
-    for (int i = 0; i < 32; ++i) { const int row = ra + i; float vn0 = 0.f, vn1 = 0.f;
-        if (row + 1 < s1) { const unsigned u = LDU(row + 1, 0), c = LDU(row + 1, 2); vn0 = bflo(u) * bflo(c); vn1 = bfhi(u) * bfhi(c); }
-        const unsigned bg = LDU(row, 1), gg = LDU(row, 3);
-        const float y0 = silu_f(bflo(gg)) * bflo(bg) * (w00 * vp0 + w10 * vc0 + w20 * vn0);
-        const float y1 = silu_f(bfhi(gg)) * bfhi(bg) * (w01 * vp1 + w11 * vc1 + w21 * vn1);
-        *(unsigned*)(Y + (size_t)row * DM + 2 * cp) = pk2(y0, y1);
-        vp0 = vc0; vp1 = vc1; vc0 = vn0; vc1 = vn1; }
-#undef LDU
+    const float* cw = p.conv_w + l * 3 * 512 + ch0;
+    float w0[8], w1[8], w2[8];
+#pragma unroll
+    for (int j = 0; j < 8; ++j) { w0[j] = cw[j]; w1[j] = cw[512 + j]; w2[j] = cw[1024 + j]; }
+#define LD16(row, sect) (*(const u32x4*)(P + (size_t)(row) * DIN + (sect) * 512 + ch0))
+    float vp[8], vc[8], vn[8], a[8], b[8];
+#pragma unroll
+    for (int j = 0; j < 8; ++j) vp[j] = 0.f;
+    if (r0 - 1 >= s0) { unpack8(LD16(r0 - 1, 0), a); unpack8(LD16(r0 - 1, 2), b);
+#pragma unroll
+        for (int j = 0; j < 8; ++j) vp[j] = a[j] * b[j]; }
+    { unpack8(LD16(r0, 0), a); unpack8(LD16(r0, 2), b);
+#pragma unroll
+      for (int j = 0; j < 8; ++j) vc[j] = a[j] * b[j]; }
+#pragma unroll 2
+    for (int i = 0; i < 8; ++i) { const int row = r0 + i;
+#pragma unroll
+        for (int j = 0; j < 8; ++j) vn[j] = 0.f;
+        if (row + 1 < s1) { unpack8(LD16(row + 1, 0), a); unpack8(LD16(row + 1, 2), b);
+#pragma unroll
+            for (int j = 0; j < 8; ++j) vn[j] = a[j] * b[j]; }
+        unpack8(LD16(row, 1), a); unpack8(LD16(row, 3), b);
+        float y[8];
+#pragma unroll
+        for (int j = 0; j < 8; ++j) y[j] = silu_f(b[j]) * a[j] * (w0[j] * vp[j] + w1[j] * vc[j] + w2[j] * vn[j]);
+        u32x4 w; w.x = pk2(y[0], y[1]); w.y = pk2(y[2], y[3]); w.z = pk2(y[4], y[5]); w.w = pk2(y[6], y[7]);
+        *(u32x4*)(Y + (size_t)row * DM + ch0) = w;
+#pragma unroll
+        for (int j = 0; j < 8; ++j) { vp[j] = vc[j]; vc[j] = vn[j]; } }
+#undef LD16
 }
 
 __device__ __forceinline__ void pool_item(const Params& p, int l, int rt, int g, LAS unsigned char* lds) {
     const int tid = otid(), R0 = rt * 64; int s0, s1; seq_bounds(R0, s0, s1);
     const bf16_t* P = (const bf16_t*)(p.ws + OFF_P); bf16_t* Y = (bf16_t*)(p.ws + OFF_HY);
-    LAS bf16_t* dt = (LAS bf16_t*)lds;
+    LAS bf16_t* ut = (LAS bf16_t*)lds;
+    LAS bf16_t* dt = ut + 80 * 136;
+    for (int c = tid; c < 1280; c += NTHREADS) { const int row = c >> 4, ch = c & 15, grow = R0 - 8 + row;
+        u32x4 v = (u32x4){0u, 0u, 0u, 0u}; if (grow >= s0 && grow < s1) v = *(const u32x4*)(P + (size_t)grow * DIN + C_PU + g * 128 + ch * 8);
+        *(LAS u32x4*)(ut + row * 136 + ch * 8) = v; }
+    __syncthreads();
     { const int cp = tid & 63, rg = tid >> 6, hw = 1 << g, t0 = R0 + rg * 8;
-#define LDU(row) (*(const unsigned*)(P + (size_t)(row) * DIN + C_PU + g * 128 + 2 * cp))
-      int lo = t0 - hw; if (lo < s0) lo = s0; int hi = t0 + hw; if (hi > s1) hi = s1;
+#define LDU(lrow) (*(const LAS unsigned*)(ut + (lrow) * 136 + 2 * cp))
       float a0 = 0.f, a1 = 0.f;
-      for (int j = lo; j < hi; ++j) { const unsigned u = LDU(j); a0 += bflo(u); a1 += bfhi(u); }
-#pragma unroll
-      for (int i = 0; i < 8; ++i) { const int t = t0 + i; const int lo_t = (t - hw < s0) ? s0 : t - hw, hi_t = (t + hw > s1) ? s1 : t + hw;
-          const float inv = 1.f / (float)(hi_t - lo_t); const unsigned u = LDU(t);
+      for (int j = -hw; j < hw; ++j) { const unsigned u = LDU(rg * 8 + 8 + j); a0 += bflo(u); a1 += bfhi(u); }
+#pragma unroll
+      for (int i = 0; i < 8; ++i) { const int t = t0 + i, lr = rg * 8 + 8 + i; const int lo_t = (t - hw < s0) ? s0 : t - hw, hi_t = (t + hw > s1) ? s1 : t + hw;
+          const float inv = 1.f / (float)(hi_t - lo_t); const unsigned u = LDU(lr);
           *(LAS unsigned*)(dt + (rg * 8 + i) * 136 + 2 * cp) = pk2(a0 * inv - bflo(u), a1 * inv - bfhi(u));
-          if (t + hw < s1) { const unsigned un = LDU(t + hw); a0 += bflo(un); a1 += bfhi(un); }
-          if (t - hw >= s0) { const unsigned uo = LDU(t - hw); a0 -= bflo(uo); a1 -= bfhi(uo); } }
+          const unsigned un = LDU(lr + hw), uo = LDU(lr - hw);
+          a0 += bflo(un) - bflo(uo); a1 += bfhi(un) - bfhi(uo); }
 #undef LDU
     }
     __syncthreads();
@@ -606,6 +633,10 @@
 #ifndef NO_POOL
     for (int it = blk; it < n_pool; it += G) pool_item(p, l, it >> 2, it & 3, lds);
 #endif
+#ifdef PROBE_CP2
+    for (int it = blk; it < n_conv; it += G) conv_item(p, l, it);
+    for (int it = blk; it < n_pool; it += G) pool_item(p, l, it >> 2, it & 3, lds);
+#endif
 #ifndef NO_LATTN
     for (int u = blk; u < 512 + n_cattn; u += G) {
         int h, qrow0, crow0, lrow0, NT;
@@ -615,7 +646,14 @@
             else { bh = u >> 4; qb = u & 15; }
             const int b = bh >> 3; h = bh & 7; qrow0 = b * SEQ + qb * 256; crow0 = NLAT + b * CTXL; lrow0 = b * SEQ; NT = 68;
         } else { const int q = u - 512, b = q >> 3; h = q & 7; qrow0 = NLAT + b * CTXL; crow0 = qrow0; lrow0 = qrow0; NT = 4; }
-        att::attn_unit(p, l, h, qrow0, crow0, lrow0, 4, NT, lam, 1.f - lam_init, (LAS char*)lds);
+        att::attn_unit<0>(p, l, h, qrow0, crow0, lrow0, 4, NT, lam, 1.f - lam_init, (LAS char*)lds, (bf16_t*)(p.ws + OFF_HY));
+    }
+#endif
+#ifdef PROBE_ATT
+    if (l == 0) for (int u = blk; u < 512; u += G) {
+        int bh, qb; if (G == 256) { const int i = u >> 8, xcd = blk & 7, j = blk >> 3; bh = xcd * 4 + i * 2 + (j >> 4); qb = j & 15; } else { bh = u >> 4; qb = u & 15; }
+        const int b = bh >> 3, h = bh & 7;
+        att::attn_unit<PROBE_ATT - 1>(p, l, h, b * SEQ + qb * 256, NLAT + b * CTXL, b * SEQ, 4, 68, lam, 1.f - lam_init, (LAS char*)lds, (bf16_t*)(p.ws + WS_END));
     }
 #endif
     __syncthreads();
@@ -669,6 +707,9 @@
         }
         grid.sync();
         if constexpr (PH_MASK & 8) phase_mix(p, l, lds);
+#ifdef PROBE_MIX2
+        grid.sync(); phase_mix(p, l, lds);
+#endif
         grid.sync();
         if constexpr (PH_MASK & 16) {
             pg8::Gemm g{(const bf16_t*)(p.ws + OFF_HY), (const bf16_t*)(p.ws + OFF_WTOUT) + (size_t)l * DM * DM, (l == 0) ? MROWS : NLAT, DM, DM};
```

Measured after the change: 2.872 ms. 5.7% less time.
